# Optimization experiments

Measured on AMD Instinct MI355X. Metric: run time of the kernel, lower is better.

## Reference

```python
"""One inference step (DEPTH layers) of a hybrid decoder with parallel head groups.

Each layer (shared residual stream, sandwich RMSNorm around every sub-layer):
  h = x + 1/2 * postnorm(SwiGLU_1(prenorm(x)))                 # macaron half-step FFN
  n = prenorm(h);  [b_a | c_a | h_a | u | v] = n @ W_in       # ONE combined input projection
    group A (short gated conv, 8 channel groups x 64):  y_a = b_a * causal_dwconv3(c_a * h_a)
    group B (chunked gMLP spatial gating, 8 heads x 64): y_b = u * (tril(W_s[h]) @ rmsnorm(v) + b_s[h])
                                                          over 128-position chunks
  h = h + postnorm(concat(rmsnorm(y_a), rmsnorm(y_b)) @ W_out)  # ONE output projection
  h = h + 1/2 * postnorm(SwiGLU_2(prenorm(h)))
  h = h + norm(sigmoid(h @ W_pg) * (p[i] @ W_pp))              # per-layer input embedding

Inputs:
  x_prompt (BATCH, SEQ, D_MODEL), x_sample (DEC_BATCH, DEC_SEQ, D_MODEL)
  p_prompt (DEPTH, BATCH, SEQ, PLE_DIM), p_sample (DEPTH, DEC_BATCH, DEC_SEQ, PLE_DIM)
  state_conv (DEPTH, DEC_BATCH, CONV_K-1, CONV_DIM): last 2 conv-input rows (c_a*h_a) of each running sequence
  weights stacked with a leading DEPTH axis.
The chunk mixer needs no state input: PAST_LEN is a multiple of CHUNK, so the sample tokens begin a new chunk.

Output tuple:
  y_prompt           (BATCH, SEQ, D_MODEL)
  y_sample           (DEC_BATCH, DEC_SEQ, D_MODEL)
  new_conv_prompt    (DEPTH, BATCH, CONV_K-1, CONV_DIM)
  new_conv_sample    (DEPTH, DEC_BATCH, CONV_K-1, CONV_DIM)
  chunk_v_prompt     (DEPTH, BATCH, n_cur(SEQ), HEADS_B, HEAD_DIM_B)        normalised v rows of the current chunk
  chunk_v_sample     (DEPTH, DEC_BATCH, n_cur(DEC_SEQ), HEADS_B, HEAD_DIM_B)
  with n_cur(L) = ((L - 1) % CHUNK) + 1.
"""
import jax, jax.numpy as jnp
from jax import lax

D_MODEL = 1024
BATCH = 8
SEQ = 2048
DEPTH = 1
DEC_BATCH = 128
DEC_SEQ = 8

MIX_WIDTH = D_MODEL
CONV_DIM = MIX_WIDTH // 2
CONV_K = 3
HEADS_B = 8
HEAD_DIM_B = (MIX_WIDTH - CONV_DIM) // HEADS_B
CHUNK_DIM = HEADS_B * HEAD_DIM_B
CHUNK = 128
D_FF = ((8 * D_MODEL // 3 + 127) // 128) * 128
PLE_DIM = 256
IN_COLS = 3 * CONV_DIM + 2 * CHUNK_DIM
EPS = 1e-6


def rmsnorm(x, g):
    xf = x.astype(jnp.float32)
    y = xf * lax.rsqrt(jnp.mean(xf * xf, axis=-1, keepdims=True) + EPS)
    return (y * g.astype(jnp.float32)).astype(x.dtype)


def swiglu(x, w_gate, w_up, w_down):
    return (jax.nn.silu(x @ w_gate) * (x @ w_up)) @ w_down


def causal_dwconv(prev, z, w):
    L = z.shape[1]
    full = jnp.concatenate([prev, z], axis=1)
    y = sum(w[k] * full[:, k:k + L] for k in range(CONV_K))
    return y, full[:, full.shape[1] - (CONV_K - 1):]


def chunk_spatial_mix(v, w_s, b_s):
    B, L, H, D = v.shape
    n_chunks = -(-L // CHUNK)
    pad = n_chunks * CHUNK - L
    vp = jnp.pad(v, ((0, 0), (0, pad), (0, 0), (0, 0))).reshape(B, n_chunks, CHUNK, H, D)
    causal = jnp.tril(jnp.ones((CHUNK, CHUNK), dtype=bool))
    wm = jnp.where(causal[None], w_s, jnp.zeros_like(w_s))
    out = jnp.einsum('hts,bcshd->bcthd', wm, vp) + b_s.T[None, None, :, :, None]
    return out.reshape(B, n_chunks * CHUNK, H, D)[:, :L]


def layer(x, p_emb, conv_prev,
          ffn1_pre_g, ffn1_post_g, ffn1_w_gate, ffn1_w_up, ffn1_w_down,
          mix_pre_g, mix_post_g, w_in, conv_w, v_norm_g, w_s, b_s, out_g_a, out_g_b, w_out,
          ffn2_pre_g, ffn2_post_g, ffn2_w_gate, ffn2_w_up, ffn2_w_down,
          ple_w_gate, ple_w_proj, ple_post_g):
    B, L, _ = x.shape
    h = x + 0.5 * rmsnorm(swiglu(rmsnorm(x, ffn1_pre_g), ffn1_w_gate, ffn1_w_up, ffn1_w_down), ffn1_post_g)
    n = rmsnorm(h, mix_pre_g)
    proj = n @ w_in
    o = 0
    b_a = proj[..., o:o + CONV_DIM]; o += CONV_DIM
    c_a = proj[..., o:o + CONV_DIM]; o += CONV_DIM
    h_a = proj[..., o:o + CONV_DIM]; o += CONV_DIM
    u = proj[..., o:o + CHUNK_DIM]; o += CHUNK_DIM
    v = proj[..., o:o + CHUNK_DIM]
    conv_out, new_conv = causal_dwconv(conv_prev, c_a * h_a, conv_w)
    y_a = b_a * conv_out
    v_n = rmsnorm(v.reshape(B, L, HEADS_B, HEAD_DIM_B), v_norm_g)
    mixed = chunk_spatial_mix(v_n, w_s, b_s)
    y_b = (u.reshape(B, L, HEADS_B, HEAD_DIM_B) * mixed).reshape(B, L, CHUNK_DIM)
    n_cur = ((L - 1) % CHUNK) + 1
    v_cur = v_n[:, L - n_cur:]
    y = jnp.concatenate([rmsnorm(y_a, out_g_a), rmsnorm(y_b, out_g_b)], axis=-1) @ w_out
    h = h + rmsnorm(y, mix_post_g)
    h = h + 0.5 * rmsnorm(swiglu(rmsnorm(h, ffn2_pre_g), ffn2_w_gate, ffn2_w_up, ffn2_w_down), ffn2_post_g)
    gate = jax.nn.sigmoid(h @ ple_w_gate)
    h = h + rmsnorm(gate * (p_emb @ ple_w_proj), ple_post_g)
    return h, new_conv, v_cur


def setup_inputs(seed: int = 0) -> dict:
    key = jax.random.key(seed)
    ks = iter(jax.random.split(key, 40))
    f32 = jnp.float32

    def nrm(shape, scale):
        return jax.random.normal(next(ks), shape, f32) * scale

    def gain(shape):
        return 1.0 + 0.05 * jax.random.normal(next(ks), shape, f32)

    d = {}
    d["x_prompt"] = nrm((BATCH, SEQ, D_MODEL), 1.0)
    d["x_sample"] = nrm((DEC_BATCH, DEC_SEQ, D_MODEL), 1.0)
    d["p_prompt"] = nrm((DEPTH, BATCH, SEQ, PLE_DIM), 1.0)
    d["p_sample"] = nrm((DEPTH, DEC_BATCH, DEC_SEQ, PLE_DIM), 1.0)
    d["state_conv"] = nrm((DEPTH, DEC_BATCH, CONV_K - 1, CONV_DIM), 1.0)
    d["ffn1_pre_g"] = gain((DEPTH, D_MODEL))
    d["ffn1_post_g"] = gain((DEPTH, D_MODEL))
    d["ffn1_w_gate"] = nrm((DEPTH, D_MODEL, D_FF), D_MODEL ** -0.5)
    d["ffn1_w_up"] = nrm((DEPTH, D_MODEL, D_FF), D_MODEL ** -0.5)
    d["ffn1_w_down"] = nrm((DEPTH, D_FF, D_MODEL), D_FF ** -0.5)
    d["mix_pre_g"] = gain((DEPTH, D_MODEL))
    d["mix_post_g"] = gain((DEPTH, D_MODEL))
    d["w_in"] = nrm((DEPTH, D_MODEL, IN_COLS), D_MODEL ** -0.5)
    d["conv_w"] = nrm((DEPTH, CONV_K, CONV_DIM), CONV_K ** -0.5)
    d["v_norm_g"] = gain((DEPTH, HEADS_B, HEAD_DIM_B))
    d["w_s"] = nrm((DEPTH, HEADS_B, CHUNK, CHUNK), CHUNK ** -0.5)
    d["b_s"] = 1.0 + nrm((DEPTH, HEADS_B, CHUNK), 0.1)
    d["out_g_a"] = gain((DEPTH, CONV_DIM))
    d["out_g_b"] = gain((DEPTH, CHUNK_DIM))
    d["w_out"] = nrm((DEPTH, MIX_WIDTH, D_MODEL), MIX_WIDTH ** -0.5)
    d["ffn2_pre_g"] = gain((DEPTH, D_MODEL))
    d["ffn2_post_g"] = gain((DEPTH, D_MODEL))
    d["ffn2_w_gate"] = nrm((DEPTH, D_MODEL, D_FF), D_MODEL ** -0.5)
    d["ffn2_w_up"] = nrm((DEPTH, D_MODEL, D_FF), D_MODEL ** -0.5)
    d["ffn2_w_down"] = nrm((DEPTH, D_FF, D_MODEL), D_FF ** -0.5)
    d["ple_w_gate"] = nrm((DEPTH, D_MODEL, D_MODEL), D_MODEL ** -0.5)
    d["ple_w_proj"] = nrm((DEPTH, PLE_DIM, D_MODEL), PLE_DIM ** -0.5)
    d["ple_post_g"] = gain((DEPTH, D_MODEL))
    return d


def reference(x_prompt, x_sample, p_prompt, p_sample, state_conv,
              ffn1_pre_g, ffn1_post_g, ffn1_w_gate, ffn1_w_up, ffn1_w_down,
              mix_pre_g, mix_post_g, w_in, conv_w, v_norm_g, w_s, b_s, out_g_a, out_g_b, w_out,
              ffn2_pre_g, ffn2_post_g, ffn2_w_gate, ffn2_w_up, ffn2_w_down,
              ple_w_gate, ple_w_proj, ple_post_g):
    hp, hs = x_prompt, x_sample
    conv_p_list, conv_s_list, vp_list, vs_list = [], [], [], []
    for i in range(DEPTH):
        w = (ffn1_pre_g[i], ffn1_post_g[i], ffn1_w_gate[i], ffn1_w_up[i], ffn1_w_down[i],
             mix_pre_g[i], mix_post_g[i], w_in[i], conv_w[i], v_norm_g[i], w_s[i], b_s[i],
             out_g_a[i], out_g_b[i], w_out[i],
             ffn2_pre_g[i], ffn2_post_g[i], ffn2_w_gate[i], ffn2_w_up[i], ffn2_w_down[i],
             ple_w_gate[i], ple_w_proj[i], ple_post_g[i])
        zeros_prev = jnp.zeros((hp.shape[0], CONV_K - 1, CONV_DIM), hp.dtype)
        hp, conv_p, v_p = layer(hp, p_prompt[i], zeros_prev, *w)
        hs, conv_s, v_s = layer(hs, p_sample[i], state_conv[i].astype(hs.dtype), *w)
        conv_p_list.append(conv_p)
        conv_s_list.append(conv_s)
        vp_list.append(v_p)
        vs_list.append(v_s)
    new_conv_prompt = jnp.stack(conv_p_list)
    new_conv_sample = jnp.stack(conv_s_list)
    chunk_v_prompt = jnp.stack(vp_list)
    chunk_v_sample = jnp.stack(vs_list)
    return (hp, hs, new_conv_prompt, new_conv_sample, chunk_v_prompt, chunk_v_sample)
```

## Files before the change

### kernel.hip

```cpp
#include <hip/hip_runtime.h>
#include <hip/hip_cooperative_groups.h>
#include <cstdio>
#include <cstdint>
namespace cg = cooperative_groups;
#define MK_DUP 0u
namespace pg8 {
#define PG8_LAS __attribute__((address_space(3)))
typedef unsigned short bf16_t;
typedef short bf16x8 __attribute__((ext_vector_type(8)));
typedef float f32x4 __attribute__((ext_vector_type(4)));
typedef unsigned u32x4 __attribute__((ext_vector_type(4)));
constexpr int BM = 256, BK = 64, HALF = 128, HTB = HALF * BK * 2  , STAGE_BYTES = 8 * HTB, NXCD = 8, WGM = 8;

__host__ __device__ __forceinline__ int lds_byte(int r, int c) { const int st = (r >> 4) * 2 + (c >> 5), rr = r & 15, cc = c & 31, ob = rr * 64 + cc * 2; return st * 1024 + (ob ^ (((ob >> 9) & 1) << 5)); }
__host__ __device__ __forceinline__ void stage_rc(int b, int& R, int& C) { const int st = b / 1024, sb = b % 1024, swz = sb ^ (((sb >> 9) & 1) << 5); R = (st >> 1) * 16 + swz / 64; C = (st & 1) * 32 + (swz % 64) / 2; }
__host__ __device__ __forceinline__ int perm32(int rho) { const int n = rho >> 4, i = rho & 15; return 8 * (i >> 2) + 4 * n + (i & 3); }

struct Unit { int pm, pn, ks; };
struct Gemm { const bf16_t* A; const bf16_t* Bt; int ld, K; };

struct StaticOrder {
    int nM, nN, nwg, G, c;
    __host__ __device__ void init(int M, int N, int G_, int c_) { nM = M / BM; nN = N / BM; nwg = nM * nN; G = G_; c = c_; }
    __host__ __device__ bool next(int i, Unit& u) const {
        const long L = (long)i * G + c; if (L >= nwg) return false;
        int wgid = (int)L; { const int q = nwg / NXCD, r = nwg % NXCD, xcd = wgid % NXCD, off = wgid / NXCD; wgid = (xcd < r ? xcd * (q + 1) : r * (q + 1) + (xcd - r) * q) + off; }
        const int nig = WGM * nN, gid = wgid / nig, fm = gid * WGM, gsz = (nM - fm) < WGM ? (nM - fm) : WGM;
        u.pm = fm + ((wgid % nig) % gsz); u.pn = (wgid % nig) / gsz; u.ks = 0; return true;
    }
    __device__ __forceinline__ void a_ready(const Unit&) const {}
    __device__ __forceinline__ void done(const Unit&) const {}
};
struct SubOrder {
    int pm0, npm, nN, nsl, G, c;
    __host__ __device__ bool next(int i, Unit& u) const {
        const int L = i * G + c; if (c < 0 || L >= npm * nN * nsl) return false;
        const int t = L / nsl; u.ks = L - t * nsl; u.pn = t % nN; u.pm = pm0 + t / nN; return true;
    }
    __device__ __forceinline__ void a_ready(const Unit&) const {}
    __device__ __forceinline__ void done(const Unit&) const {}
};
typedef unsigned u32x2 __attribute__((ext_vector_type(2)));

__device__ __forceinline__ unsigned cvt_pk_bf16(float lo, float hi) { unsigned r; asm("v_cvt_pk_bf16_f32 %0, %1, %2" : "=v"(r) : "v"(lo), "v"(hi)); return r; }
__device__ __forceinline__ float sigmoid_f(float x) { return __builtin_amdgcn_rcpf(1.0f + __builtin_amdgcn_exp2f(x * -1.44269504089f)); }

struct EpiF32 {
    static constexpr bool PERM = false, AFTER_DRAIN = false;
    float* C; int ldc;
    __device__ __forceinline__ void operator()(const f32x4 (&acc)[2][2][4][2], const Unit& u, int wr, int wc, int fr, int fq) const {
        const int row0 = u.pm * BM + wr * 64 + fr, col0 = u.pn * BM + wc * 32 + 4 * fq;
#pragma unroll
        for (int ai = 0; ai < 2; ++ai)
#pragma unroll
            for (int m = 0; m < 4; ++m) { float* rowp = C + (size_t)(row0 + ai * HALF + m * 16) * ldc + col0;
#pragma unroll
                for (int bj = 0; bj < 2; ++bj)
#pragma unroll
                    for (int n = 0; n < 2; ++n) *(f32x4*)(rowp + bj * HALF + n * 16) = acc[ai][bj][m][n]; }
    }
};
struct EpiPle {
    static constexpr bool PERM = false, AFTER_DRAIN = false;
    bf16_t* T; const float* P; int ldc;
    __device__ __forceinline__ void operator()(const f32x4 (&acc)[2][2][4][2], const Unit& u, int wr, int wc, int fr, int fq) const {
        const int row0 = u.pm * BM + wr * 64 + fr, col0 = u.pn * BM + wc * 32 + 4 * fq;
#pragma unroll
        for (int ai = 0; ai < 2; ++ai)
#pragma unroll
            for (int m = 0; m < 4; ++m) { const size_t off = (size_t)(row0 + ai * HALF + m * 16) * ldc + col0;
#pragma unroll
                for (int bj = 0; bj < 2; ++bj)
#pragma unroll
                    for (int n = 0; n < 2; ++n) { const f32x4 p = *(const f32x4*)(P + off + bj * HALF + n * 16); const f32x4 a = acc[ai][bj][m][n];
                        u32x2 w; w.x = cvt_pk_bf16(sigmoid_f(a.x) * p.x, sigmoid_f(a.y) * p.y); w.y = cvt_pk_bf16(sigmoid_f(a.z) * p.z, sigmoid_f(a.w) * p.w);
                        *(u32x2*)(T + off + bj * HALF + n * 16) = w; } }
    }
};
struct EpiF32Slab {
    static constexpr bool PERM = false, AFTER_DRAIN = false;
    float* base; int pm0;
    __device__ __forceinline__ void operator()(const f32x4 (&acc)[2][2][4][2], const Unit& u, int wr, int wc, int fr, int fq) const {
        const int row0 = (u.pm - pm0) * BM + wr * 64 + fr, col0 = u.pn * BM + wc * 32 + 4 * fq;
        float* C = base + ((size_t)u.ks << 20);
#pragma unroll
        for (int ai = 0; ai < 2; ++ai)
#pragma unroll
            for (int m = 0; m < 4; ++m) { float* rowp = C + (size_t)(row0 + ai * HALF + m * 16) * 1024 + col0;
#pragma unroll
                for (int bj = 0; bj < 2; ++bj)
#pragma unroll
                    for (int n = 0; n < 2; ++n) *(f32x4*)(rowp + bj * HALF + n * 16) = acc[ai][bj][m][n]; }
    }
};
struct EpiBf16 {
    static constexpr bool PERM = true, AFTER_DRAIN = false;
    bf16_t* O; int ldc;
    __device__ __forceinline__ void operator()(const f32x4 (&acc)[2][2][4][2], const Unit& u, int wr, int wc, int fr, int fq) const {
        const int row0 = u.pm * BM + wr * 64 + fr, col0 = u.pn * BM + wc * 32 + 8 * fq;
#pragma unroll
        for (int ai = 0; ai < 2; ++ai)
#pragma unroll
            for (int m = 0; m < 4; ++m) { bf16_t* rowp = O + (size_t)(row0 + ai * HALF + m * 16) * ldc + col0;
#pragma unroll
                for (int bj = 0; bj < 2; ++bj) { const f32x4 v0 = acc[ai][bj][m][0], v1 = acc[ai][bj][m][1];
                    u32x4 w; w.x = cvt_pk_bf16(v0[0], v0[1]); w.y = cvt_pk_bf16(v0[2], v0[3]); w.z = cvt_pk_bf16(v1[0], v1[1]); w.w = cvt_pk_bf16(v1[2], v1[3]);
                    *(u32x4*)(rowp + bj * HALF) = w; } }
    }
};
struct EpiSwiglu {
    static constexpr bool PERM = true, AFTER_DRAIN = false;
    bf16_t* O; int ldc;
    __device__ __forceinline__ void operator()(const f32x4 (&acc)[2][2][4][2], const Unit& u, int wr, int wc, int fr, int fq) const {
        const int row0 = u.pm * BM + wr * 64 + fr, col0 = u.pn * HALF + wc * 32 + 8 * fq;
#pragma unroll
        for (int ai = 0; ai < 2; ++ai)
#pragma unroll
            for (int m = 0; m < 4; ++m) { bf16_t* rowp = O + (size_t)(row0 + ai * HALF + m * 16) * ldc + col0;
                const f32x4 g0 = acc[ai][0][m][0], g1 = acc[ai][0][m][1], u0 = acc[ai][1][m][0], u1 = acc[ai][1][m][1];
                f32x4 v0, v1;
#pragma unroll
                for (int j = 0; j < 4; ++j) { v0[j] = g0[j] * sigmoid_f(g0[j]) * u0[j]; v1[j] = g1[j] * sigmoid_f(g1[j]) * u1[j]; }
                u32x4 w; w.x = cvt_pk_bf16(v0[0], v0[1]); w.y = cvt_pk_bf16(v0[2], v0[3]); w.z = cvt_pk_bf16(v1[0], v1[1]); w.w = cvt_pk_bf16(v1[2], v1[3]);
                *(u32x4*)rowp = w; }
    }
};

template <class Epi, class Sched, bool ALIGN_EPI = false, bool SP2 = false>
__device__ __forceinline__ void gemm_phase(PG8_LAS unsigned char* lds, const Gemm g, const Sched& S, const Epi& E) {
    const int tid = threadIdx.x, wid = __builtin_amdgcn_readfirstlane(tid >> 6), lane = tid & 63, wr = wid >> 2, wc = wid & 3, fr = lane & 15, fq = lane >> 4;
    const int K = g.K, nt = K / BK;
    unsigned voffA[2], voffB[2];
#pragma unroll
    for (int i = 0; i < 2; ++i) { int R, C; stage_rc(tid * 16 + i * 8192, R, C); const int Rb = Epi::PERM ? ((R & ~31) + perm32(R & 31)) : R;
        voffA[i] = (unsigned)(R * g.ld + C) * 2u; voffB[i] = (unsigned)(Rb * g.ld + C) * 2u; }
    const size_t kstep = (size_t)(BK * 2);
    const size_t hstepA = (size_t)HALF * g.ld * 2, hstepB = hstepA;
    const size_t kslice = (size_t)K * 2;
    const unsigned ldsw = (unsigned)wid * 1024u;
    const int aoff = lds_byte(wr * 64 + fr, fq * 8), boff = lds_byte(wc * 32 + fr, fq * 8);
#define PG8_SA(b, h) (((b) * 2 + (h)) * HTB)
#define PG8_SB(b, h) ((4 + (b) * 2 + (h)) * HTB)
#define PG8_STAGE(bufoff, gbase, voff) do { _Pragma("unroll") for (int _i = 0; _i < 2; ++_i) \
        __builtin_amdgcn_global_load_lds((const unsigned*)((const char*)(gbase) + (voff)[_i]), (PG8_LAS unsigned*)(lds + (bufoff) + ldsw + _i * 8192), 16, 0, 0); } while (0)
#define PG8_LDA(dst, b, h) do { _Pragma("unroll") for (int m = 0; m < 4; ++m) _Pragma("unroll") for (int k = 0; k < 2; ++k) dst[m][k] = *(const PG8_LAS bf16x8*)(lds + PG8_SA(b, h) + aoff + m * 2048 + k * 1024); } while (0)
#define PG8_LDB(dst, b, h) do { _Pragma("unroll") for (int n = 0; n < 2; ++n) _Pragma("unroll") for (int k = 0; k < 2; ++k) dst[n][k] = *(const PG8_LAS bf16x8*)(lds + PG8_SB(b, h) + boff + n * 2048 + k * 1024); } while (0)
#define PG8_MMA(ai, bj, At, Bt) do { __builtin_amdgcn_s_setprio(1); _Pragma("unroll") for (int m = 0; m < 4; ++m) _Pragma("unroll") for (int n = 0; n < 2; ++n) _Pragma("unroll") for (int k = 0; k < 2; ++k) \
        acc[ai][bj][m][n] = __builtin_amdgcn_mfma_f32_16x16x32_bf16(Bt[n][k], At[m][k], acc[ai][bj][m][n], 0, 0, 0); __builtin_amdgcn_s_setprio(0); } while (0)
#define PG8_WAIT_V(n) asm volatile("s_waitcnt vmcnt(" #n ")" ::: "memory")
#define PG8_WAIT_L(n) asm volatile("s_waitcnt lgkmcnt(" #n ")" ::: "memory")
#define PG8_BAR __builtin_amdgcn_s_barrier()
#define PG8_SCHED __builtin_amdgcn_sched_barrier(0)
    Unit cur, nxt; int ui = 0;
    if (!S.next(0, cur)) return;
    f32x4 acc[2][2][4][2];
#pragma unroll
    for (int a = 0; a < 2; ++a)
#pragma unroll
        for (int b = 0; b < 2; ++b)
#pragma unroll
            for (int m = 0; m < 4; ++m)
#pragma unroll
                for (int n = 0; n < 2; ++n) acc[a][b][m][n] = (f32x4){0.f, 0.f, 0.f, 0.f};
    bf16x8 At[4][2], B0[2][2], B1[2][2];
    const char* cA = (const char*)g.A + (size_t)cur.pm * 2 * hstepA + (size_t)cur.ks * kslice; const char* cB = (const char*)g.Bt + (size_t)cur.pn * 2 * hstepB + (size_t)cur.ks * kslice;
    S.a_ready(cur);
    if constexpr (SP2) {
        PG8_STAGE(PG8_SB(0, 0), cB, voffB); PG8_STAGE(PG8_SB(0, 1), cB + hstepB, voffB); PG8_STAGE(PG8_SA(0, 0), cA, voffA); PG8_STAGE(PG8_SA(0, 1), cA + hstepA, voffA);
        if (wr == 1) PG8_BAR;
        PG8_WAIT_V(2); PG8_BAR;
        PG8_STAGE(PG8_SB(1, 0), cB + kstep, voffB); PG8_STAGE(PG8_SA(1, 0), cA + kstep, voffA); PG8_STAGE(PG8_SB(1, 1), cB + hstepB + kstep, voffB);
        PG8_WAIT_V(6); PG8_BAR;
    } else {
        PG8_STAGE(PG8_SB(0, 0), cB, voffB); PG8_STAGE(PG8_SA(0, 0), cA, voffA); PG8_STAGE(PG8_SB(0, 1), cB + hstepB, voffB); PG8_STAGE(PG8_SA(0, 1), cA + hstepA, voffA);
        if (wr == 1) PG8_BAR;
        PG8_WAIT_V(4); PG8_BAR;
        PG8_STAGE(PG8_SB(1, 0), cB + kstep, voffB); PG8_STAGE(PG8_SA(1, 0), cA + kstep, voffA); PG8_STAGE(PG8_SB(1, 1), cB + hstepB + kstep, voffB);
        PG8_WAIT_V(6); PG8_BAR;
    }
    for (;;) {
        const bool has_next = S.next(ui + 1, nxt);
        const char* nA = has_next ? (const char*)g.A + (size_t)nxt.pm * 2 * hstepA + (size_t)nxt.ks * kslice : cA; const char* nB = has_next ? (const char*)g.Bt + (size_t)nxt.pn * 2 * hstepB + (size_t)nxt.ks * kslice : cB;
        for (int t = 0; t < nt; t += 2) {
            const bool last = (t == nt - 2);
            const char* a1 = cA + (size_t)(t + 1) * kstep;
            const char* a2 = last ? nA : cA + (size_t)(t + 2) * kstep; const char* b2 = last ? nB : cB + (size_t)(t + 2) * kstep;
            const char* a3 = a2 + kstep; const char* b3 = b2 + kstep;
            if (last && has_next) S.a_ready(nxt);
            if constexpr (SP2) {
            PG8_LDB(B0, 0, 0); PG8_LDB(B1, 0, 1); PG8_SCHED; PG8_LDA(At, 0, 0); PG8_STAGE(PG8_SA(1, 1), a1 + hstepA, voffA);
            PG8_WAIT_V(8); PG8_WAIT_L(0); PG8_BAR; PG8_MMA(0, 0, At, B0); PG8_MMA(0, 1, At, B1); PG8_BAR; PG8_SCHED;
            PG8_LDA(At, 0, 1); PG8_STAGE(PG8_SB(0, 0), b2, voffB); PG8_STAGE(PG8_SB(0, 1), b2 + hstepB, voffB); PG8_STAGE(PG8_SA(0, 0), a2, voffA);
            PG8_WAIT_V(8); PG8_WAIT_L(0); PG8_BAR; PG8_MMA(1, 0, At, B0); PG8_MMA(1, 1, At, B1); PG8_BAR; PG8_SCHED;
            PG8_LDB(B0, 1, 0); PG8_LDB(B1, 1, 1); PG8_SCHED; PG8_LDA(At, 1, 0); PG8_STAGE(PG8_SA(0, 1), a2 + hstepA, voffA);
            PG8_WAIT_V(8); PG8_WAIT_L(0); PG8_BAR; PG8_MMA(0, 0, At, B0); PG8_MMA(0, 1, At, B1); PG8_BAR; PG8_SCHED;
            PG8_LDA(At, 1, 1); PG8_STAGE(PG8_SB(1, 0), b3, voffB); PG8_STAGE(PG8_SB(1, 1), b3 + hstepB, voffB); PG8_STAGE(PG8_SA(1, 0), a3, voffA);
            PG8_WAIT_V(8); PG8_WAIT_L(0); PG8_BAR; PG8_MMA(1, 0, At, B0); PG8_MMA(1, 1, At, B1); PG8_BAR; PG8_SCHED;
            } else {
            PG8_LDB(B0, 0, 0); PG8_SCHED; PG8_LDA(At, 0, 0); PG8_STAGE(PG8_SA(1, 1), a1 + hstepA, voffA);
            PG8_WAIT_L(8); PG8_BAR; PG8_WAIT_L(0); PG8_MMA(0, 0, At, B0); PG8_BAR; PG8_SCHED;
            PG8_LDB(B1, 0, 1); PG8_STAGE(PG8_SB(0, 0), b2, voffB);
            PG8_BAR; PG8_WAIT_L(0); PG8_MMA(0, 1, At, B1); PG8_BAR;
            PG8_LDA(At, 0, 1); PG8_STAGE(PG8_SA(0, 0), a2, voffA);
            PG8_BAR; PG8_WAIT_L(0); PG8_MMA(1, 0, At, B0); PG8_BAR; PG8_SCHED;
            PG8_STAGE(PG8_SB(0, 1), b2 + hstepB, voffB);
            PG8_WAIT_V(6); PG8_BAR; PG8_MMA(1, 1, At, B1); PG8_BAR;
            PG8_LDB(B0, 1, 0); PG8_SCHED; PG8_LDA(At, 1, 0); PG8_STAGE(PG8_SA(0, 1), a2 + hstepA, voffA);
            PG8_WAIT_L(8); PG8_BAR; PG8_WAIT_L(0); PG8_MMA(0, 0, At, B0); PG8_BAR; PG8_SCHED;
            PG8_LDB(B1, 1, 1); PG8_STAGE(PG8_SB(1, 0), b3, voffB);
            PG8_BAR; PG8_WAIT_L(0); PG8_MMA(0, 1, At, B1); PG8_BAR;
            PG8_LDA(At, 1, 1); PG8_STAGE(PG8_SA(1, 0), a3, voffA);
            PG8_BAR; PG8_WAIT_L(0); PG8_MMA(1, 0, At, B0); PG8_BAR; PG8_SCHED;
            PG8_STAGE(PG8_SB(1, 1), b3 + hstepB, voffB);
            PG8_WAIT_V(6); PG8_BAR; PG8_MMA(1, 1, At, B1); PG8_BAR;
            }
        }
        if constexpr (ALIGN_EPI) { if (wr == 0) PG8_BAR; }
        if constexpr (!Epi::AFTER_DRAIN) { E(acc, cur, wr, wc, fr, fq); S.done(cur); }
        if (!has_next) break;
#pragma unroll
        for (int a = 0; a < 2; ++a)
#pragma unroll
            for (int b = 0; b < 2; ++b)
#pragma unroll
                for (int m = 0; m < 4; ++m)
#pragma unroll
                    for (int n = 0; n < 2; ++n) acc[a][b][m][n] = (f32x4){0.f, 0.f, 0.f, 0.f};
        cur = nxt; cA = nA; cB = nB; ++ui;
        if constexpr (ALIGN_EPI) { if (wr == 1) PG8_BAR; }
    }
    PG8_WAIT_V(0);
    if constexpr (!ALIGN_EPI) { if (wr == 0) PG8_BAR; }
    PG8_BAR;
    if constexpr (Epi::AFTER_DRAIN) { E.fused(acc, cur, wr, wc, fr, fq, lds, wid, lane); S.done(cur); }
#undef PG8_SA
#undef PG8_SB
#undef PG8_STAGE
#undef PG8_LDA
#undef PG8_LDB
#undef PG8_MMA
#undef PG8_WAIT_V
#undef PG8_WAIT_L
#undef PG8_BAR
#undef PG8_SCHED
}
}

using pg8::bf16_t; using pg8::bf16x8; using pg8::f32x4; using pg8::u32x4; using pg8::u32x2; using pg8::cvt_pk_bf16;
#define LAS __attribute__((address_space(3)))
#define XB_TMO      128
#define XB_XCNT(j)  (256  + 64 * (j))
#define XB_XSUB(j)  (1280 + 64 * (j))
#define XB_XGEN(j)  (2304 + 64 * (j))
#define XB_TOP      3328
#define XB_TOPGEN   3392
#define XCD_BAR_WORDS 3456
#define XB_SPIN_CAP (1u << 18)

__device__ __forceinline__ unsigned xb_ld(unsigned* p)              { return __hip_atomic_load(p, __ATOMIC_RELAXED, __HIP_MEMORY_SCOPE_AGENT); }
__device__ __forceinline__ unsigned xb_add(unsigned* p, unsigned v) { return __hip_atomic_fetch_add(p, v, __ATOMIC_RELAXED, __HIP_MEMORY_SCOPE_AGENT); }
__device__ __forceinline__ unsigned xb_xcc_id() { return (unsigned)__builtin_amdgcn_s_getreg((3 << 11) | 20) & 0xFu; }
#define XB_SPIN(cond, bar) do { unsigned _sp = 0; while (cond) { __builtin_amdgcn_s_sleep(1); \
    if ((++_sp & 255u) == 0u) { if (xb_ld(&(bar)[XB_TMO])) break; if (_sp > XB_SPIN_CAP) { atomicAdd(&(bar)[XB_TMO], 1u); break; } } } } while (0)

struct XcdBarrier {
    unsigned* bar; unsigned x;
    volatile LAS unsigned* st;
};

__device__ __forceinline__ XcdBarrier xcd_barrier_post(unsigned* bar, volatile LAS unsigned* st) {
    XcdBarrier b; b.bar = bar; b.x = xb_xcc_id(); b.st = st;
    if (threadIdx.x == 0) (void)xb_add(&bar[XB_XCNT(b.x)], 1u);
    return b;
}
__device__ __forceinline__ void xcd_barrier_complete(unsigned* bar, unsigned x, unsigned& nloc, unsigned& nx) {
    const unsigned G = gridDim.x * gridDim.y * gridDim.z;
    unsigned sum, cnt, mine, sp = 0u;
    for (;;) {
        sum = 0u; cnt = 0u; mine = 0u;
#pragma unroll
        for (unsigned j = 0; j < 16; ++j) { const unsigned c = xb_ld(&bar[XB_XCNT(j)]); sum += c; cnt += (c > 0u) ? 1u : 0u; mine = (j == x) ? c : mine; }
        if (sum == G) break;
        __builtin_amdgcn_s_sleep(1);
        if ((++sp & 255u) == 0u) { if (xb_ld(&bar[XB_TMO])) break; if (sp > XB_SPIN_CAP) { atomicAdd(&bar[XB_TMO], 1u); break; } }
    }
    nloc = mine > 0u ? mine : 1u; nx = cnt > 0u ? cnt : 1u;
}

__device__ __forceinline__ void xcd_barrier(const XcdBarrier& b) {
    asm volatile("s_waitcnt vmcnt(0)" ::: "memory");
    __syncthreads();
    if (threadIdx.x == 0) {
        unsigned* bar = b.bar;
        __builtin_amdgcn_s_waitcnt(0);
        unsigned nloc = b.st[0], nx = b.st[1];
        if (nloc == 0u) { xcd_barrier_complete(bar, b.x, nloc, nx); b.st[0] = nloc; b.st[1] = nx; }
        const unsigned old = xb_add(&bar[XB_XSUB(b.x)], 1u);
        const unsigned gen = old / nloc;
        if (old + 1u == (gen + 1u) * nloc) {
            __builtin_amdgcn_fence(__ATOMIC_RELEASE, "agent");
            asm volatile("s_waitcnt vmcnt(0)" ::: "memory");
            const unsigned og = xb_add(&bar[XB_TOP], 1u);
            const unsigned tg = og / nx;
            if (og + 1u == (tg + 1u) * nx) xb_add(&bar[XB_TOPGEN], 1u);
            else XB_SPIN(xb_ld(&bar[XB_TOPGEN]) == tg, bar);
            __builtin_amdgcn_fence(__ATOMIC_ACQUIRE, "agent");
            xb_add(&bar[XB_XGEN(b.x)], 1u);
            asm volatile("s_waitcnt vmcnt(0)" ::: "memory");
        } else {
            XB_SPIN(xb_ld(&bar[XB_XGEN(b.x)]) == gen, bar);
            __builtin_amdgcn_fence(__ATOMIC_ACQUIRE, "agent");
            asm volatile("s_waitcnt vmcnt(0)" ::: "memory");
        }
    }
    __syncthreads();
}


#ifndef MK_DUP
#define MK_DUP 0u
#endif
#ifndef MK_COOP
#define MK_COOP 1
#endif
constexpr int M_ = 17408, MP_ = 16384, DM = 1024, FF = 2816, NGU = 5632, NIN = 2560, PLE = 256;
constexpr float EPS_ = 1e-6f;
constexpr int LDS_BYTES = 147456;
constexpr int NPHASE = 14;
constexpr size_t WS_WGU1 = 0;
constexpr size_t WS_WD1 = WS_WGU1 + (size_t)NGU * DM * 2;
constexpr size_t WS_WIN = WS_WD1 + (size_t)DM * FF * 2;
constexpr size_t WS_WOUT = WS_WIN + (size_t)NIN * DM * 2;
constexpr size_t WS_WGU2 = WS_WOUT + (size_t)DM * DM * 2;
constexpr size_t WS_WD2 = WS_WGU2 + (size_t)NGU * DM * 2;
constexpr size_t WS_WPG = WS_WD2 + (size_t)DM * FF * 2;
constexpr size_t WS_WPP = WS_WPG + (size_t)DM * DM * 2;
constexpr size_t WS_XN = WS_WPP + (size_t)DM * PLE * 2;
constexpr size_t WS_ACT = WS_XN + (size_t)M_ * DM * 2;
constexpr size_t WS_D = WS_ACT + (size_t)M_ * FF * 2;
constexpr size_t WS_SLAB = WS_D + (size_t)M_ * DM * 2;
constexpr size_t WS_END = WS_SLAB + (size_t)11 * 1024 * 1024 * 4;
constexpr size_t WS_BAR = WS_END;
constexpr size_t WS_TOTAL = WS_BAR + (size_t)XCD_BAR_WORDS * 4;
constexpr size_t WS_PROJ = WS_ACT;
constexpr size_t WS_PP = WS_ACT;
constexpr size_t WS_PB = WS_ACT + (size_t)M_ * DM * 4;
static_assert(WS_PB + (size_t)M_ * PLE * 2 <= WS_D, "aliases fit");
constexpr size_t OUT_NCP = 17825792, OUT_NCS = 17833984, OUT_CVP = 17965056, OUT_CVS = 18489344;

struct Args { const float* in[28]; float* out; unsigned char* ws; int ph_lo, ph_hi; };

__device__ __forceinline__ float wave_sum(float v) {
#pragma unroll
    for (int o = 1; o < 64; o <<= 1) v += __shfl_xor(v, o);
    return v;
}
__device__ __forceinline__ float bf_lo(unsigned w) { return __uint_as_float(w << 16); }
__device__ __forceinline__ float bf_hi(unsigned w) { return __uint_as_float(w & 0xffff0000u); }
__device__ __forceinline__ float dot4(f32x4 a) { return (a.x * a.x + a.y * a.y) + (a.z * a.z + a.w * a.w); }
#define LDS_WAIT() asm volatile("s_waitcnt lgkmcnt(0)" ::: "memory")

__device__ __forceinline__ void transpose_item(const float* __restrict__ W, int K, int N, bf16_t* __restrict__ WT, int k0, int n0, int drow0, LAS float* scr, int lane) {
#pragma unroll 8
    for (int i = 0; i < 32; ++i) { const int kk = 2 * i + (lane >> 5); scr[kk * 33 + (lane & 31)] = W[(size_t)(k0 + kk) * N + n0 + (lane & 31)]; }
    LDS_WAIT();
    const int c = lane & 7;
#pragma unroll
    for (int j = 0; j < 4; ++j) { const int n = (lane >> 3) + 8 * j; const LAS float* s = scr + (8 * c) * 33 + n;
        u32x4 o; o.x = cvt_pk_bf16(s[0 * 33], s[1 * 33]); o.y = cvt_pk_bf16(s[2 * 33], s[3 * 33]); o.z = cvt_pk_bf16(s[4 * 33], s[5 * 33]); o.w = cvt_pk_bf16(s[6 * 33], s[7 * 33]);
        *(u32x4*)(WT + (size_t)(drow0 + n) * K + k0 + 8 * c) = o; }
    LDS_WAIT();
}

__device__ __forceinline__ f32x4 bf4(unsigned a, unsigned b) { return (f32x4){bf_lo(a), bf_hi(a), bf_lo(b), bf_hi(b)}; }
template <int MODE>
__device__ __forceinline__ void rowpass(const bf16_t* __restrict__ dbuf, const float* __restrict__ slab, int nsl, const float* __restrict__ pp, const float* resP, const float* resS, float* hout, bf16_t* __restrict__ xn,
                                        const float* __restrict__ gpost, float sc, const float* __restrict__ gnext, int gw, int NGW, int lane) {
    f32x4 gp[4], gn[4];
#pragma unroll
    for (int j = 0; j < 4; ++j) { gp[j] = (MODE & 1) ? ((const f32x4*)gpost)[lane + 64 * j] : (f32x4){0.f, 0.f, 0.f, 0.f}; gn[j] = (MODE & 4) ? ((const f32x4*)gnext)[lane + 64 * j] : (f32x4){0.f, 0.f, 0.f, 0.f}; }
    for (int m = gw; m < M_; m += NGW) {
        const float* rrow = (m < MP_) ? resP + (size_t)m * DM : resS + (size_t)(m - MP_) * DM;
        f32x4 h[4];
#pragma unroll
        for (int j = 0; j < 4; ++j) h[j] = ((const f32x4*)rrow)[lane + 64 * j];
        if (MODE & 1) {
            f32x4 d[4]; float ss = 0.f;
            if (m < MP_) { const u32x2* dr = (const u32x2*)(dbuf + (size_t)m * DM) + lane;
#pragma unroll
                for (int j = 0; j < 4; ++j) { const u32x2 w = dr[64 * j]; d[j] = bf4(w.x, w.y); } }
            else { const f32x4* sr = (const f32x4*)(slab + (size_t)(m - MP_) * DM) + lane;
#pragma unroll
                for (int j = 0; j < 4; ++j) d[j] = sr[64 * j];
                for (int s = 1; s < nsl; ++s) { sr += (1 << 18);
#pragma unroll
                    for (int j = 0; j < 4; ++j) d[j] += sr[64 * j]; }
                if (MODE & 16) { const f32x4* pr = (const f32x4*)(pp + (size_t)m * DM) + lane;
#pragma unroll
                    for (int j = 0; j < 4; ++j) { const f32x4 p = pr[64 * j]; d[j].x = pg8::sigmoid_f(d[j].x) * p.x; d[j].y = pg8::sigmoid_f(d[j].y) * p.y; d[j].z = pg8::sigmoid_f(d[j].z) * p.z; d[j].w = pg8::sigmoid_f(d[j].w) * p.w; } } }
#pragma unroll
            for (int j = 0; j < 4; ++j) ss += dot4(d[j]);
            const float rs = sc * rsqrtf(wave_sum(ss) * (1.0f / DM) + EPS_);
#pragma unroll
            for (int j = 0; j < 4; ++j) h[j] += d[j] * rs * gp[j];
        }
        if (MODE & 2) { f32x4* ho = (f32x4*)(hout + (size_t)m * DM) + lane;
#pragma unroll
            for (int j = 0; j < 4; ++j) ho[64 * j] = h[j]; }
        if (MODE & 4) {
            float s2 = 0.f;
#pragma unroll
            for (int j = 0; j < 4; ++j) s2 += dot4(h[j]);
            const float rs2 = rsqrtf(wave_sum(s2) * (1.0f / DM) + EPS_);
            u32x2* o = (u32x2*)(xn + (size_t)m * DM) + lane;
#pragma unroll
            for (int j = 0; j < 4; ++j) { const f32x4 v = h[j] * rs2 * gn[j]; u32x2 w; w.x = cvt_pk_bf16(v.x, v.y); w.y = cvt_pk_bf16(v.z, v.w); o[64 * j] = w; }
        } else if (MODE & 8) {
            u32x2* o = (u32x2*)(xn + (size_t)m * DM) + lane;
#pragma unroll
            for (int j = 0; j < 4; ++j) { const f32x4 v = h[j]; u32x2 w; w.x = cvt_pk_bf16(v.x, v.y); w.y = cvt_pk_bf16(v.z, v.w); o[64 * j] = w; }
        }
    }
}

__device__ __forceinline__ void mixer_phase(const Args& a, LAS unsigned char* lds, const bf16_t* __restrict__ PROJ, bf16_t* __restrict__ YC, int wave, int lane) {
    constexpr int VP = 272;
    LAS float* part = (LAS float*)(lds + 512 * VP);
    const int fr = lane & 15, fq = lane >> 4;
    const float* __restrict__ wsm = a.in[15]; const float* __restrict__ bsm = a.in[16];
    float* out = a.out;
    for (int u = blockIdx.x; u < 272; u += gridDim.x) {
        const bool samp = (u >= 256);
        const int R0 = u * 64;
        int s0 = 0, t0 = 0;
        if (!samp) { s0 = (u & 31) * 64; t0 = s0 & 127; }
        const int CB = R0 - t0, kext = t0 + 64;
        {
            const f32x4 vg0 = *(const f32x4*)(a.in[14] + lane * 8), vg1 = *(const f32x4*)(a.in[14] + lane * 8 + 4);
            for (int s = wave; s < kext; s += 8) {
                const int row = CB + s;
                const u32x4 raw = *(const u32x4*)(PROJ + (size_t)row * NIN + 2048 + lane * 8);
                f32x4 v0 = bf4(raw.x, raw.y), v1 = bf4(raw.z, raw.w);
                float ss = dot4(v0) + dot4(v1);
                ss += __shfl_xor(ss, 1); ss += __shfl_xor(ss, 2); ss += __shfl_xor(ss, 4);
                const float rs = rsqrtf(ss * (1.0f / 64.0f) + EPS_);
                v0 = v0 * rs * vg0; v1 = v1 * rs * vg1;
                LAS bf16_t* dst = (LAS bf16_t*)(lds + (lane * 8) * VP + s * 2);
                const unsigned p0 = cvt_pk_bf16(v0.x, v0.y), p1 = cvt_pk_bf16(v0.z, v0.w), p2 = cvt_pk_bf16(v1.x, v1.y), p3 = cvt_pk_bf16(v1.z, v1.w);
                dst[0 * (VP / 2)] = (bf16_t)(p0 & 0xffffu); dst[1 * (VP / 2)] = (bf16_t)(p0 >> 16);
                dst[2 * (VP / 2)] = (bf16_t)(p1 & 0xffffu); dst[3 * (VP / 2)] = (bf16_t)(p1 >> 16);
                dst[4 * (VP / 2)] = (bf16_t)(p2 & 0xffffu); dst[5 * (VP / 2)] = (bf16_t)(p2 >> 16);
                dst[6 * (VP / 2)] = (bf16_t)(p3 & 0xffffu); dst[7 * (VP / 2)] = (bf16_t)(p3 >> 16);
                if (s >= t0) {
                    if (samp) { float* o = out + OUT_CVS + (size_t)(row - MP_) * 512 + lane * 8; *(f32x4*)o = v0; *(f32x4*)(o + 4) = v1; }
                    else if (s0 - t0 == 1920) { float* o = out + OUT_CVP + (size_t)((u >> 5) * 128 + s) * 512 + lane * 8; *(f32x4*)o = v0; *(f32x4*)(o + 4) = v1; }
                }
            }
        }
        __syncthreads();
        const int h = wave;
        f32x4 acc[4][4];
#pragma unroll
        for (int i = 0; i < 4; ++i)
#pragma unroll
            for (int j = 0; j < 4; ++j) acc[i][j] = (f32x4){0.f, 0.f, 0.f, 0.f};
        const int nkb = kext >> 5;
        for (int kb = 0; kb < nkb; ++kb) {
            bf16x8 af[4];
#pragma unroll
            for (int tb = 0; tb < 4; ++tb) {
                f32x4 w0, w1; int lim;
                if (!samp) { const int tt = t0 + tb * 16 + fr, sb = kb * 32 + fq * 8; const float* wp = wsm + (size_t)(h * 128 + tt) * 128 + sb;
                    w0 = *(const f32x4*)wp; w1 = *(const f32x4*)(wp + 4); lim = tt - sb; }
                else { const int tt = fr & 7; const float* wp = wsm + (size_t)(h * 128 + tt) * 128;
                    w0 = *(const f32x4*)wp; w1 = *(const f32x4*)(wp + 4); lim = ((kb * 4 + fq) == (tb * 2 + (fr >> 3))) ? tt : -1; }
                w0.x = (0 <= lim) ? w0.x : 0.f; w0.y = (1 <= lim) ? w0.y : 0.f; w0.z = (2 <= lim) ? w0.z : 0.f; w0.w = (3 <= lim) ? w0.w : 0.f;
                w1.x = (4 <= lim) ? w1.x : 0.f; w1.y = (5 <= lim) ? w1.y : 0.f; w1.z = (6 <= lim) ? w1.z : 0.f; w1.w = (7 <= lim) ? w1.w : 0.f;
                u32x4 pk; pk.x = cvt_pk_bf16(w0.x, w0.y); pk.y = cvt_pk_bf16(w0.z, w0.w); pk.z = cvt_pk_bf16(w1.x, w1.y); pk.w = cvt_pk_bf16(w1.z, w1.w);
                af[tb] = __builtin_bit_cast(bf16x8, pk);
            }
#pragma unroll
            for (int db = 0; db < 4; ++db) {
                const bf16x8 bfv = *(const LAS bf16x8*)(lds + (h * 64 + db * 16 + fr) * VP + (kb * 32 + fq * 8) * 2);
#pragma unroll
                for (int tb = 0; tb < 4; ++tb) acc[tb][db] = __builtin_amdgcn_mfma_f32_16x16x32_bf16(bfv, af[tb], acc[tb][db], 0, 0, 0);
            }
        }
#pragma unroll
        for (int tb = 0; tb < 4; ++tb) {
            const int t = tb * 16 + fr; const int tt = samp ? (fr & 7) : (t0 + t); const float bias = bsm[h * 128 + tt];
            const bf16_t* up = PROJ + (size_t)(R0 + t) * NIN + 1536 + h * 64 + fq * 4;
            float s = 0.f;
#pragma unroll
            for (int db = 0; db < 4; ++db) { const u32x2 ur = *(const u32x2*)(up + db * 16); const f32x4 uu = bf4(ur.x, ur.y);
                const f32x4 y = uu * (acc[tb][db] + bias); acc[tb][db] = y; s += dot4(y); }
            s += __shfl_xor(s, 16); s += __shfl_xor(s, 32);
            if (fq == 0) part[h * 64 + t] = s;
        }
        __syncthreads();
#pragma unroll
        for (int tb = 0; tb < 4; ++tb) {
            const int t = tb * 16 + fr; float tot = 0.f;
#pragma unroll
            for (int hh = 0; hh < 8; ++hh) tot += part[hh * 64 + t];
            const float rs = rsqrtf(tot * (1.0f / 512.0f) + EPS_);
            bf16_t* yp = YC + (size_t)(R0 + t) * DM + 512 + h * 64 + fq * 4;
#pragma unroll
            for (int db = 0; db < 4; ++db) { const f32x4 gb = *(const f32x4*)(a.in[18] + h * 64 + db * 16 + fq * 4); const f32x4 y = acc[tb][db] * rs * gb;
                u32x2 w; w.x = cvt_pk_bf16(y.x, y.y); w.y = cvt_pk_bf16(y.z, y.w); *(u32x2*)(yp + db * 16) = w; }
        }
        {
            const int c0 = lane * 8; const float* cw = a.in[13];
            const f32x4 w0a = *(const f32x4*)(cw + c0), w0b = *(const f32x4*)(cw + c0 + 4), w1a = *(const f32x4*)(cw + 512 + c0), w1b = *(const f32x4*)(cw + 512 + c0 + 4),
                        w2a = *(const f32x4*)(cw + 1024 + c0), w2b = *(const f32x4*)(cw + 1024 + c0 + 4);
            const f32x4 gaa = *(const f32x4*)(a.in[17] + c0), gab = *(const f32x4*)(a.in[17] + c0 + 4);
            f32x4 zp2a = {0.f, 0.f, 0.f, 0.f}, zp2b = zp2a, zp1a = zp2a, zp1b = zp2a;
            const int rb = R0 + wave * 8; const int sb_ = (u - 256) * 8 + wave;
            if (samp) { const float* st = a.in[4] + (size_t)sb_ * 1024 + c0; zp2a = *(const f32x4*)st; zp2b = *(const f32x4*)(st + 4); zp1a = *(const f32x4*)(st + 512); zp1b = *(const f32x4*)(st + 516); }
            else if (s0 + wave * 8 > 0) {
                const bf16_t* p2 = PROJ + (size_t)(rb - 2) * NIN + c0; const bf16_t* p1 = p2 + NIN;
                const u32x4 c2 = *(const u32x4*)(p2 + 512), h2 = *(const u32x4*)(p2 + 1024), c1 = *(const u32x4*)(p1 + 512), h1 = *(const u32x4*)(p1 + 1024);
                zp2a = bf4(c2.x, c2.y) * bf4(h2.x, h2.y); zp2b = bf4(c2.z, c2.w) * bf4(h2.z, h2.w); zp1a = bf4(c1.x, c1.y) * bf4(h1.x, h1.y); zp1b = bf4(c1.z, c1.w) * bf4(h1.z, h1.w);
            }
            f32x4 ya[8], yb[8]; float ss[8];
#pragma unroll
            for (int i = 0; i < 8; ++i) {
                const bf16_t* pr = PROJ + (size_t)(rb + i) * NIN + c0;
                const u32x4 braw = *(const u32x4*)pr, craw = *(const u32x4*)(pr + 512), hraw = *(const u32x4*)(pr + 1024);
                const f32x4 za = bf4(craw.x, craw.y) * bf4(hraw.x, hraw.y), zb = bf4(craw.z, craw.w) * bf4(hraw.z, hraw.w);
                const f32x4 ca = w0a * zp2a + w1a * zp1a + w2a * za, cb = w0b * zp2b + w1b * zp1b + w2b * zb;
                ya[i] = bf4(braw.x, braw.y) * ca; yb[i] = bf4(braw.z, braw.w) * cb;
                ss[i] = wave_sum(dot4(ya[i]) + dot4(yb[i]));
                if (i >= 6) {
                    if (samp) { float* o = out + OUT_NCS + ((size_t)sb_ * 2 + (i - 6)) * 512 + c0; *(f32x4*)o = za; *(f32x4*)(o + 4) = zb; }
                    else if ((u & 31) == 31 && wave == 7) { float* o = out + OUT_NCP + ((size_t)(u >> 5) * 2 + (i - 6)) * 512 + c0; *(f32x4*)o = za; *(f32x4*)(o + 4) = zb; }
                }
                zp2a = zp1a; zp2b = zp1b; zp1a = za; zp1b = zb;
            }
#pragma unroll
            for (int i = 0; i < 8; ++i) {
                const float rs = rsqrtf(ss[i] * (1.0f / 512.0f) + EPS_);
                const f32x4 y0 = ya[i] * rs * gaa, y1 = yb[i] * rs * gab;
                u32x4 w; w.x = cvt_pk_bf16(y0.x, y0.y); w.y = cvt_pk_bf16(y0.z, y0.w); w.z = cvt_pk_bf16(y1.x, y1.y); w.w = cvt_pk_bf16(y1.z, y1.w);
                *(u32x4*)(YC + (size_t)(rb + i) * DM + c0) = w;
            }
        }
        __syncthreads();
    }
}

__device__ __forceinline__ int fresh_tid() { int t = threadIdx.x; asm volatile("" : "+v"(t)); return t; }
template <bool COOP>
__global__ void __launch_bounds__(512, 2) fwd_kernel(Args a) {
    extern __shared__ __attribute__((aligned(16))) unsigned char lds_raw[];
    LAS unsigned char* lds = (LAS unsigned char*)lds_raw;
    const int tid = threadIdx.x;
    const int G = gridDim.x, NGW = G * 8;
#define LANE_ (fresh_tid() & 63)
#define WAVE_ (__builtin_amdgcn_readfirstlane(fresh_tid() >> 6))
#define GW_ ((int)blockIdx.x * 8 + WAVE_)
    unsigned char* ws = a.ws;
    bf16_t* WGU1 = (bf16_t*)(ws + WS_WGU1); bf16_t* WD1 = (bf16_t*)(ws + WS_WD1); bf16_t* WIN = (bf16_t*)(ws + WS_WIN); bf16_t* WOUT = (bf16_t*)(ws + WS_WOUT);
    bf16_t* WGU2 = (bf16_t*)(ws + WS_WGU2); bf16_t* WD2 = (bf16_t*)(ws + WS_WD2); bf16_t* WPG = (bf16_t*)(ws + WS_WPG); bf16_t* WPP = (bf16_t*)(ws + WS_WPP);
    bf16_t* XN = (bf16_t*)(ws + WS_XN); bf16_t* ACT = (bf16_t*)(ws + WS_ACT); bf16_t* PROJ = (bf16_t*)(ws + WS_PROJ); bf16_t* PB = (bf16_t*)(ws + WS_PB);
    bf16_t* DB = (bf16_t*)(ws + WS_D); float* SLAB = (float*)(ws + WS_SLAB); float* PP = (float*)(ws + WS_PP);
    float* H = a.out;
#define IN(k) (a.ph_lo <= (k) && (k) < a.ph_hi)
#define REP(k) for (int rep_ = 0; rep_ < (((MK_DUP >> (k)) & 1u) ? 2 : 1); ++rep_)
    XcdBarrier bar; bar.bar = (unsigned*)(ws + WS_BAR); bar.x = 0; bar.st = nullptr;
    if (COOP) {
        volatile LAS unsigned* st = (volatile LAS unsigned*)(lds + LDS_BYTES - 16);
        if (tid < 4) st[tid] = 0u;
        __syncthreads();
        bar = xcd_barrier_post((unsigned*)(ws + WS_BAR), st);
        if (a.ph_lo < 0) cg::this_grid().sync();
    }
#define SEAM(k) do { if (COOP && IN(k) && IN((k) + 1)) xcd_barrier(bar); } while (0)

    if (IN(0)) REP(0) {
        const int lane = LANE_, wave = WAVE_, gw = GW_; LAS float* scr = (LAS float*)(lds + wave * 8448);
        constexpr int I_G = (DM / 64) * (FF / 32), I_D = (FF / 64) * (DM / 32), I_IN = (DM / 64) * (NIN / 32), I_O = (DM / 64) * (DM / 32), I_PP = (PLE / 64) * (DM / 32);
        constexpr int NITEMS = 4 * I_G + 2 * I_D + I_IN + 2 * I_O + I_PP;
        for (int it = gw; it < NITEMS; it += NGW) {
            int r = it; const float* W; int K, N; bf16_t* WT; int mode = 0;
            if (r < I_G) { W = a.in[7]; K = DM; N = FF; WT = WGU1; mode = 1; }
            else if ((r -= I_G) < I_G) { W = a.in[8]; K = DM; N = FF; WT = WGU1; mode = 2; }
            else if ((r -= I_G) < I_G) { W = a.in[22]; K = DM; N = FF; WT = WGU2; mode = 1; }
            else if ((r -= I_G) < I_G) { W = a.in[23]; K = DM; N = FF; WT = WGU2; mode = 2; }
            else if ((r -= I_G) < I_D) { W = a.in[9]; K = FF; N = DM; WT = WD1; }
            else if ((r -= I_D) < I_D) { W = a.in[24]; K = FF; N = DM; WT = WD2; }
            else if ((r -= I_D) < I_IN) { W = a.in[12]; K = DM; N = NIN; WT = WIN; }
            else if ((r -= I_IN) < I_O) { W = a.in[19]; K = DM; N = DM; WT = WOUT; }
            else if ((r -= I_O) < I_O) { W = a.in[25]; K = DM; N = DM; WT = WPG; }
            else { r -= I_O; W = a.in[26]; K = PLE; N = DM; WT = WPP; }
            const int nblk = N / 32, kb = r / nblk, nb = r % nblk, k0 = 64 * kb, n0 = 32 * nb;
            int drow0 = n0; if (mode) drow0 = (n0 >> 7) * 256 + (n0 & 127) + (mode == 2 ? 128 : 0);
            transpose_item(W, K, N, WT, k0, n0, drow0, scr, lane);
        }
        rowpass<4>(nullptr, nullptr, 0, nullptr, a.in[0], a.in[1], nullptr, XN, nullptr, 0.f, a.in[5], gw, NGW, lane);
    }
    SEAM(0);
    const int bid = (int)blockIdx.x;
#define GEMM_FULL(EPI, Aop, Bop, KK, MM, NN, ...) do { pg8::Gemm g_{Aop, Bop, KK, KK}; pg8::StaticOrder S_; S_.init(MM, NN, G, bid); pg8::EPI E_{__VA_ARGS__}; \
        pg8::gemm_phase<pg8::EPI, pg8::StaticOrder, true, true>(lds, g_, S_, E_); } while (0)
#define GEMM_SPLIT(Aop, Bop, KK, NSL, ROT) do { pg8::Gemm g_{Aop, Bop, KK, 256}; pg8::SubOrder S_{64, 4, 4, NSL, G, (bid + (ROT)) % G}; pg8::EpiF32Slab E_{SLAB, 64}; \
        pg8::gemm_phase<pg8::EpiF32Slab, pg8::SubOrder, true, true>(lds, g_, S_, E_); } while (0)
    if (IN(1)) REP(1) GEMM_FULL(EpiSwiglu, XN, WGU1, DM, M_, NGU, ACT, FF);
    SEAM(1);
    if (IN(2)) REP(2) { GEMM_FULL(EpiBf16, ACT, WD1, FF, MP_, DM, DB, DM); GEMM_SPLIT(ACT, WD1, FF, 11, 0); }
    SEAM(2);
    if (IN(3)) REP(3) rowpass<1 | 2 | 4>(DB, SLAB, 11, nullptr, a.in[0], a.in[1], H, XN, a.in[6], 0.5f, a.in[10], GW_, NGW, LANE_);
    SEAM(3);
    if (IN(4)) REP(4) GEMM_FULL(EpiBf16, XN, WIN, DM, M_, NIN, PROJ, NIN);
    SEAM(4);
    if (IN(5)) REP(5) mixer_phase(a, lds, PROJ, XN, WAVE_, LANE_);
    SEAM(5);
    if (IN(6)) REP(6) { GEMM_FULL(EpiBf16, XN, WOUT, DM, MP_, DM, DB, DM); GEMM_SPLIT(XN, WOUT, DM, 4, 0); }
    SEAM(6);
    if (IN(7)) rowpass<1 | 2 | 4>(DB, SLAB, 4, nullptr, H, H + (size_t)MP_ * DM, H, XN, a.in[11], 1.0f, a.in[20], GW_, NGW, LANE_);
    SEAM(7);
    if (IN(8)) REP(8) GEMM_FULL(EpiSwiglu, XN, WGU2, DM, M_, NGU, ACT, FF);
    SEAM(8);
    if (IN(9)) REP(9) { GEMM_FULL(EpiBf16, ACT, WD2, FF, MP_, DM, DB, DM); GEMM_SPLIT(ACT, WD2, FF, 11, 0); }
    SEAM(9);
    if (IN(10)) {
        rowpass<1 | 2 | 8>(DB, SLAB, 11, nullptr, H, H + (size_t)MP_ * DM, H, XN, a.in[21], 0.5f, nullptr, GW_, NGW, LANE_);
        const int lane = LANE_, gw = GW_;
        for (int m = gw; m < M_; m += NGW) { const float* pr = (m < MP_) ? a.in[2] + (size_t)m * PLE : a.in[3] + (size_t)(m - MP_) * PLE;
            const f32x4 v = ((const f32x4*)pr)[lane]; u32x2 w; w.x = cvt_pk_bf16(v.x, v.y); w.y = cvt_pk_bf16(v.z, v.w); ((u32x2*)(PB + (size_t)m * PLE))[lane] = w; }
    }
    SEAM(10);
    if (IN(11)) REP(11) { GEMM_FULL(EpiF32, PB, WPP, PLE, MP_, DM, PP, DM);
        { pg8::Gemm g_{PB, WPP, PLE, PLE}; pg8::SubOrder S_{64, 4, 4, 1, G, (bid >= 64 && bid < 80) ? bid - 64 : -1}; pg8::EpiF32 E_{PP, DM};
          pg8::gemm_phase<pg8::EpiF32, pg8::SubOrder, true, true>(lds, g_, S_, E_); } }
    if (IN(12)) REP(12) { GEMM_FULL(EpiPle, XN, WPG, DM, MP_, DM, DB, PP, DM); GEMM_SPLIT(XN, WPG, DM, 4, 0); }
    SEAM(12);
    if (IN(13)) rowpass<1 | 2 | 16>(DB, SLAB, 4, PP, H, H + (size_t)MP_ * DM, H, nullptr, a.in[27], 1.0f, nullptr, GW_, NGW, LANE_);
#undef IN
#undef SEAM
}

extern "C" void kernel_launch(void* const* d_in, const int* in_sizes, int n_in, void* d_out, int out_size, void* d_ws, size_t ws_size, hipStream_t stream) {
    static int grid = 0;
    if (grid == 0) {
        if (n_in != 28 || out_size != 19013632 || ws_size < WS_TOTAL) { fprintf(stderr, "kernel_launch: unexpected shapes: n_in %d out %d ws %zu (need %zu)\n", n_in, out_size, ws_size, (size_t)WS_TOTAL); grid = -1; return; }
        int dev = 0, cus = 0, per_cu = 0;
        if (hipGetDevice(&dev) != hipSuccess || hipDeviceGetAttribute(&cus, hipDeviceAttributeMultiprocessorCount, dev) != hipSuccess) { fprintf(stderr, "kernel_launch: device query failed\n"); grid = -1; return; }
        if (hipFuncSetAttribute((const void*)fwd_kernel<true>, hipFuncAttributeMaxDynamicSharedMemorySize, LDS_BYTES) != hipSuccess ||
            hipFuncSetAttribute((const void*)fwd_kernel<false>, hipFuncAttributeMaxDynamicSharedMemorySize, LDS_BYTES) != hipSuccess) { fprintf(stderr, "kernel_launch: hipFuncSetAttribute failed\n"); grid = -1; return; }
        if (hipOccupancyMaxActiveBlocksPerMultiprocessor(&per_cu, (const void*)fwd_kernel<true>, 512, LDS_BYTES) != hipSuccess || per_cu < 1) { fprintf(stderr, "kernel_launch: occupancy query says %d blocks per CU\n", per_cu); per_cu = 1; }
        (void)hipGetLastError();
        grid = cus * per_cu;
        fprintf(stderr, "kernel_launch: grid %d (cus %d x %d)\n", grid, cus, per_cu);
    }
    if (grid < 0) return;
    Args a{};
    for (int i = 0; i < 28; ++i) a.in[i] = (const float*)d_in[i];
    a.out = (float*)d_out; a.ws = (unsigned char*)d_ws;
#if MK_COOP
    if (hipMemsetAsync((char*)d_ws + WS_BAR, 0, (size_t)XCD_BAR_WORDS * 4, stream) != hipSuccess) { fprintf(stderr, "kernel_launch: memset of the barrier words failed\n"); return; }
    a.ph_lo = 0; a.ph_hi = NPHASE;
    void* args[] = {&a};
    const hipError_t e = hipLaunchCooperativeKernel((const void*)fwd_kernel<true>, dim3(grid), dim3(512), args, LDS_BYTES, stream);
    if (e != hipSuccess) fprintf(stderr, "kernel_launch: cooperative launch failed: %s (grid %d)\n", hipGetErrorString(e), grid);
#else
    for (int p = 0; p < NPHASE; ++p) { a.ph_lo = p; a.ph_hi = p + 1; hipLaunchKernelGGL(fwd_kernel<false>, dim3(grid), dim3(512), LDS_BYTES, stream, a); }
#endif
}
```

Measured before the change: 1.060 ms.

## Fold prenorm gains into weights, keep residual in bf16, batch rowpass loads

The prenorm gain vectors are multiplied into the transposed weights, and the per-row rsqrt is saved so GEMM epilogues apply it. That removes the separately normalized XN activation. The residual stream is stored in bf16 (HB) instead of fp32 H, which cuts rowpass traffic. Rowpass now processes four rows per iteration to overlap loads, and the mixer is restructured with preloaded weight fragments and a larger LDS layout. Split-K slabs are relocated into aliased buffers. The change risks precision loss from the bf16 residual and adds register pressure.

```diff
diff --git a/kernel.hip b/kernel.hip
--- a/kernel.hip
+++ b/kernel.hip
@@ -79,10 +79,10 @@
 };
 struct EpiF32Slab {
     static constexpr bool PERM = false, AFTER_DRAIN = false;
-    float* base; int pm0;
+    float* base0; float* base1; int n0; int pm0;
     __device__ __forceinline__ void operator()(const f32x4 (&acc)[2][2][4][2], const Unit& u, int wr, int wc, int fr, int fq) const {
         const int row0 = (u.pm - pm0) * BM + wr * 64 + fr, col0 = u.pn * BM + wc * 32 + 4 * fq;
-        float* C = base + ((size_t)u.ks << 20);
+        float* C = (u.ks < n0) ? base0 + ((size_t)u.ks << 20) : base1 + ((size_t)(u.ks - n0) << 20);
 #pragma unroll
         for (int ai = 0; ai < 2; ++ai)
 #pragma unroll
@@ -95,29 +95,29 @@
 };
 struct EpiBf16 {
     static constexpr bool PERM = true, AFTER_DRAIN = false;
-    bf16_t* O; int ldc;
+    bf16_t* O; int ldc; const float* rs;
     __device__ __forceinline__ void operator()(const f32x4 (&acc)[2][2][4][2], const Unit& u, int wr, int wc, int fr, int fq) const {
         const int row0 = u.pm * BM + wr * 64 + fr, col0 = u.pn * BM + wc * 32 + 8 * fq;
 #pragma unroll
         for (int ai = 0; ai < 2; ++ai)
 #pragma unroll
-            for (int m = 0; m < 4; ++m) { bf16_t* rowp = O + (size_t)(row0 + ai * HALF + m * 16) * ldc + col0;
-#pragma unroll
-                for (int bj = 0; bj < 2; ++bj) { const f32x4 v0 = acc[ai][bj][m][0], v1 = acc[ai][bj][m][1];
+            for (int m = 0; m < 4; ++m) { const int row = row0 + ai * HALF + m * 16; bf16_t* rowp = O + (size_t)row * ldc + col0; const float r = rs ? rs[row] : 1.0f;
+#pragma unroll
+                for (int bj = 0; bj < 2; ++bj) { const f32x4 v0 = acc[ai][bj][m][0] * r, v1 = acc[ai][bj][m][1] * r;
                     u32x4 w; w.x = cvt_pk_bf16(v0[0], v0[1]); w.y = cvt_pk_bf16(v0[2], v0[3]); w.z = cvt_pk_bf16(v1[0], v1[1]); w.w = cvt_pk_bf16(v1[2], v1[3]);
                     *(u32x4*)(rowp + bj * HALF) = w; } }
     }
 };
 struct EpiSwiglu {
     static constexpr bool PERM = true, AFTER_DRAIN = false;
-    bf16_t* O; int ldc;
+    bf16_t* O; int ldc; const float* rs;
     __device__ __forceinline__ void operator()(const f32x4 (&acc)[2][2][4][2], const Unit& u, int wr, int wc, int fr, int fq) const {
         const int row0 = u.pm * BM + wr * 64 + fr, col0 = u.pn * HALF + wc * 32 + 8 * fq;
 #pragma unroll
         for (int ai = 0; ai < 2; ++ai)
 #pragma unroll
-            for (int m = 0; m < 4; ++m) { bf16_t* rowp = O + (size_t)(row0 + ai * HALF + m * 16) * ldc + col0;
-                const f32x4 g0 = acc[ai][0][m][0], g1 = acc[ai][0][m][1], u0 = acc[ai][1][m][0], u1 = acc[ai][1][m][1];
+            for (int m = 0; m < 4; ++m) { const int row = row0 + ai * HALF + m * 16; bf16_t* rowp = O + (size_t)row * ldc + col0; const float r = rs[row];
+                const f32x4 g0 = acc[ai][0][m][0] * r, g1 = acc[ai][0][m][1] * r, u0 = acc[ai][1][m][0] * r, u1 = acc[ai][1][m][1] * r;
                 f32x4 v0, v1;
 #pragma unroll
                 for (int j = 0; j < 4; ++j) { v0[j] = g0[j] * sigmoid_f(g0[j]) * u0[j]; v1[j] = g1[j] * sigmoid_f(g1[j]) * u1[j]; }
@@ -335,17 +335,20 @@
 constexpr size_t WS_WD2 = WS_WGU2 + (size_t)NGU * DM * 2;
 constexpr size_t WS_WPG = WS_WD2 + (size_t)DM * FF * 2;
 constexpr size_t WS_WPP = WS_WPG + (size_t)DM * DM * 2;
-constexpr size_t WS_XN = WS_WPP + (size_t)DM * PLE * 2;
-constexpr size_t WS_ACT = WS_XN + (size_t)M_ * DM * 2;
+constexpr size_t WS_YC = WS_WPP + (size_t)DM * PLE * 2;
+constexpr size_t WS_ACT = WS_YC + (size_t)M_ * DM * 2;
 constexpr size_t WS_D = WS_ACT + (size_t)M_ * FF * 2;
-constexpr size_t WS_SLAB = WS_D + (size_t)M_ * DM * 2;
-constexpr size_t WS_END = WS_SLAB + (size_t)11 * 1024 * 1024 * 4;
+constexpr size_t WS_HB = WS_D + (size_t)M_ * DM * 2;
+constexpr size_t WS_SLAB2 = WS_HB + (size_t)M_ * DM * 2;
+constexpr size_t WS_RS = WS_SLAB2 + (size_t)3 * 1024 * 1024 * 4;
+constexpr size_t WS_END = WS_RS + (size_t)M_ * 4;
 constexpr size_t WS_BAR = WS_END;
 constexpr size_t WS_TOTAL = WS_BAR + (size_t)XCD_BAR_WORDS * 4;
 constexpr size_t WS_PROJ = WS_ACT;
 constexpr size_t WS_PP = WS_ACT;
 constexpr size_t WS_PB = WS_ACT + (size_t)M_ * DM * 4;
-static_assert(WS_PB + (size_t)M_ * PLE * 2 <= WS_D, "aliases fit");
+constexpr size_t WS_SLAB4 = WS_PB + (size_t)M_ * PLE * 2;
+static_assert(WS_SLAB4 + (size_t)4 * 1024 * 1024 * 4 <= WS_D, "aliases fit");
 constexpr size_t OUT_NCP = 17825792, OUT_NCS = 17833984, OUT_CVP = 17965056, OUT_CVS = 18489344;
 
 struct Args { const float* in[28]; float* out; unsigned char* ws; int ph_lo, ph_hi; };
@@ -360,9 +363,12 @@
 __device__ __forceinline__ float dot4(f32x4 a) { return (a.x * a.x + a.y * a.y) + (a.z * a.z + a.w * a.w); }
 #define LDS_WAIT() asm volatile("s_waitcnt lgkmcnt(0)" ::: "memory")
 
-__device__ __forceinline__ void transpose_item(const float* __restrict__ W, int K, int N, bf16_t* __restrict__ WT, int k0, int n0, int drow0, LAS float* scr, int lane) {
-#pragma unroll 8
-    for (int i = 0; i < 32; ++i) { const int kk = 2 * i + (lane >> 5); scr[kk * 33 + (lane & 31)] = W[(size_t)(k0 + kk) * N + n0 + (lane & 31)]; }
+__device__ __forceinline__ void transpose_item(const float* __restrict__ W, int K, int N, bf16_t* __restrict__ WT, int k0, int n0, int drow0, LAS float* scr, int lane, const float* __restrict__ gk) {
+    float g8[8]; f32x4 v8[8];
+#pragma unroll
+    for (int i = 0; i < 8; ++i) { const int kk = 8 * i + (lane >> 3); v8[i] = *(const f32x4*)(W + (size_t)(k0 + kk) * N + n0 + (lane & 7) * 4); g8[i] = gk ? gk[k0 + kk] : 1.0f; }
+#pragma unroll
+    for (int i = 0; i < 8; ++i) { const int kk = 8 * i + (lane >> 3); LAS float* d = scr + kk * 33 + (lane & 7) * 4; const f32x4 v = v8[i] * g8[i]; d[0] = v.x; d[1] = v.y; d[2] = v.z; d[3] = v.w; }
     LDS_WAIT();
     const int c = lane & 7;
 #pragma unroll
@@ -374,58 +380,86 @@
 
 __device__ __forceinline__ f32x4 bf4(unsigned a, unsigned b) { return (f32x4){bf_lo(a), bf_hi(a), bf_lo(b), bf_hi(b)}; }
 template <int MODE>
-__device__ __forceinline__ void rowpass(const bf16_t* __restrict__ dbuf, const float* __restrict__ slab, int nsl, const float* __restrict__ pp, const float* resP, const float* resS, float* hout, bf16_t* __restrict__ xn,
-                                        const float* __restrict__ gpost, float sc, const float* __restrict__ gnext, int gw, int NGW, int lane) {
-    f32x4 gp[4], gn[4];
-#pragma unroll
-    for (int j = 0; j < 4; ++j) { gp[j] = (MODE & 1) ? ((const f32x4*)gpost)[lane + 64 * j] : (f32x4){0.f, 0.f, 0.f, 0.f}; gn[j] = (MODE & 4) ? ((const f32x4*)gnext)[lane + 64 * j] : (f32x4){0.f, 0.f, 0.f, 0.f}; }
-    for (int m = gw; m < M_; m += NGW) {
-        const float* rrow = (m < MP_) ? resP + (size_t)m * DM : resS + (size_t)(m - MP_) * DM;
-        f32x4 h[4];
-#pragma unroll
-        for (int j = 0; j < 4; ++j) h[j] = ((const f32x4*)rrow)[lane + 64 * j];
+__device__ __forceinline__ void rp_load_res(int m, const float* __restrict__ resP, const float* __restrict__ resS, const bf16_t* hb, int lane, f32x4 (&h)[4]) {
+    if (MODE & 2) { const float* rrow = (m < MP_) ? resP + (size_t)m * DM : resS + (size_t)(m - MP_) * DM;
+#pragma unroll
+        for (int j = 0; j < 4; ++j) h[j] = ((const f32x4*)rrow)[lane + 64 * j]; }
+    else { const u32x2* hr = (const u32x2*)(hb + (size_t)m * DM) + lane;
+#pragma unroll
+        for (int j = 0; j < 4; ++j) { const u32x2 w = hr[64 * j]; h[j] = bf4(w.x, w.y); } }
+}
+template <int MODE>
+__device__ __forceinline__ void rp_finish(int m, f32x4 (&h)[4], f32x4 (&d)[4], const f32x4 (&gp)[4], float sc, bf16_t* hb, float* __restrict__ rsv, float* __restrict__ outf, int lane) {
+    if (MODE & 1) {
+        float ss = 0.f;
+#pragma unroll
+        for (int j = 0; j < 4; ++j) ss += dot4(d[j]);
+        const float rs = sc * rsqrtf(wave_sum(ss) * (1.0f / DM) + EPS_);
+#pragma unroll
+        for (int j = 0; j < 4; ++j) h[j] += d[j] * rs * gp[j];
+    }
+    if (MODE & 4) {
+        float s2 = 0.f;
+#pragma unroll
+        for (int j = 0; j < 4; ++j) s2 += dot4(h[j]);
+        const float rs2 = rsqrtf(wave_sum(s2) * (1.0f / DM) + EPS_);
+        if (lane == 0) rsv[m] = rs2;
+        u32x2* o = (u32x2*)(hb + (size_t)m * DM) + lane;
+#pragma unroll
+        for (int j = 0; j < 4; ++j) { const f32x4 v = h[j]; u32x2 w; w.x = cvt_pk_bf16(v.x, v.y); w.y = cvt_pk_bf16(v.z, v.w); o[64 * j] = w; }
+    }
+    if (MODE & 8) { f32x4* ho = (f32x4*)(outf + (size_t)m * DM) + lane;
+#pragma unroll
+        for (int j = 0; j < 4; ++j) ho[64 * j] = h[j]; }
+}
+template <int MODE, int NSL, int N0>
+__device__ __forceinline__ void rowpass(const bf16_t* __restrict__ dbuf, const float* slab0, const float* slab1, const float* __restrict__ pp, const float* __restrict__ resP, const float* __restrict__ resS,
+                                        bf16_t* hb, float* __restrict__ rsv, float* __restrict__ outf, const float* __restrict__ gpost, float sc, int gw, int NGW, int lane) {
+    f32x4 gp[4];
+#pragma unroll
+    for (int j = 0; j < 4; ++j) gp[j] = (MODE & 1) ? ((const f32x4*)gpost)[lane + 64 * j] : (f32x4){0.f, 0.f, 0.f, 0.f};
+    constexpr int NR = 4;
+    for (int m0 = gw; m0 < MP_; m0 += NR * NGW) {
+        f32x4 hh[NR][4], dd[NR][4]; u32x2 ww[NR][4];
+#pragma unroll
+        for (int q = 0; q < NR; ++q) { const int m = m0 + q * NGW; if (m < MP_) rp_load_res<MODE>(m, resP, resS, hb, lane, hh[q]); }
         if (MODE & 1) {
-            f32x4 d[4]; float ss = 0.f;
-            if (m < MP_) { const u32x2* dr = (const u32x2*)(dbuf + (size_t)m * DM) + lane;
-#pragma unroll
-                for (int j = 0; j < 4; ++j) { const u32x2 w = dr[64 * j]; d[j] = bf4(w.x, w.y); } }
-            else { const f32x4* sr = (const f32x4*)(slab + (size_t)(m - MP_) * DM) + lane;
-#pragma unroll
-                for (int j = 0; j < 4; ++j) d[j] = sr[64 * j];
-                for (int s = 1; s < nsl; ++s) { sr += (1 << 18);
-#pragma unroll
-                    for (int j = 0; j < 4; ++j) d[j] += sr[64 * j]; }
-                if (MODE & 16) { const f32x4* pr = (const f32x4*)(pp + (size_t)m * DM) + lane;
-#pragma unroll
-                    for (int j = 0; j < 4; ++j) { const f32x4 p = pr[64 * j]; d[j].x = pg8::sigmoid_f(d[j].x) * p.x; d[j].y = pg8::sigmoid_f(d[j].y) * p.y; d[j].z = pg8::sigmoid_f(d[j].z) * p.z; d[j].w = pg8::sigmoid_f(d[j].w) * p.w; } } }
-#pragma unroll
-            for (int j = 0; j < 4; ++j) ss += dot4(d[j]);
-            const float rs = sc * rsqrtf(wave_sum(ss) * (1.0f / DM) + EPS_);
-#pragma unroll
-            for (int j = 0; j < 4; ++j) h[j] += d[j] * rs * gp[j];
-        }
-        if (MODE & 2) { f32x4* ho = (f32x4*)(hout + (size_t)m * DM) + lane;
-#pragma unroll
-            for (int j = 0; j < 4; ++j) ho[64 * j] = h[j]; }
-        if (MODE & 4) {
-            float s2 = 0.f;
-#pragma unroll
-            for (int j = 0; j < 4; ++j) s2 += dot4(h[j]);
-            const float rs2 = rsqrtf(wave_sum(s2) * (1.0f / DM) + EPS_);
-            u32x2* o = (u32x2*)(xn + (size_t)m * DM) + lane;
-#pragma unroll
-            for (int j = 0; j < 4; ++j) { const f32x4 v = h[j] * rs2 * gn[j]; u32x2 w; w.x = cvt_pk_bf16(v.x, v.y); w.y = cvt_pk_bf16(v.z, v.w); o[64 * j] = w; }
-        } else if (MODE & 8) {
-            u32x2* o = (u32x2*)(xn + (size_t)m * DM) + lane;
-#pragma unroll
-            for (int j = 0; j < 4; ++j) { const f32x4 v = h[j]; u32x2 w; w.x = cvt_pk_bf16(v.x, v.y); w.y = cvt_pk_bf16(v.z, v.w); o[64 * j] = w; }
-        }
+#pragma unroll
+            for (int q = 0; q < NR; ++q) { const int m = m0 + q * NGW; if (m < MP_) { const u32x2* dr = (const u32x2*)(dbuf + (size_t)m * DM) + lane;
+#pragma unroll
+                for (int j = 0; j < 4; ++j) ww[q][j] = dr[64 * j]; } }
+#pragma unroll
+            for (int q = 0; q < NR; ++q)
+#pragma unroll
+                for (int j = 0; j < 4; ++j) dd[q][j] = bf4(ww[q][j].x, ww[q][j].y);
+        }
+#pragma unroll
+        for (int q = 0; q < NR; ++q) { const int m = m0 + q * NGW; if (m < MP_) rp_finish<MODE>(m, hh[q], dd[q], gp, sc, hb, rsv, outf, lane); }
+    }
+    if (((gw & 1) == 0)) for (int r = (gw >> 3) * 4 + ((gw & 7) >> 1); r < M_ - MP_; r += (NGW >> 3) * 4) {
+        const int m = MP_ + r;
+        f32x4 h[4], d[4];
+        rp_load_res<MODE>(m, resP, resS, hb, lane, h);
+        if (MODE & 1) {
+#pragma unroll
+            for (int j = 0; j < 4; ++j) { f32x4 t[NSL > 0 ? NSL : 1];
+#pragma unroll
+                for (int s = 0; s < NSL; ++s) t[s] = ((const f32x4*)(((s < N0) ? slab0 + ((size_t)s << 20) : slab1 + ((size_t)(s - N0) << 20)) + (size_t)r * DM))[lane + 64 * j];
+                f32x4 acc = {0.f, 0.f, 0.f, 0.f};
+#pragma unroll
+                for (int s = 0; s < NSL; ++s) acc += t[s];
+                d[j] = acc; }
+            if (MODE & 16) { const f32x4* pr = (const f32x4*)(pp + (size_t)m * DM) + lane;
+#pragma unroll
+                for (int j = 0; j < 4; ++j) { const f32x4 p = pr[64 * j]; d[j].x = pg8::sigmoid_f(d[j].x) * p.x; d[j].y = pg8::sigmoid_f(d[j].y) * p.y; d[j].z = pg8::sigmoid_f(d[j].z) * p.z; d[j].w = pg8::sigmoid_f(d[j].w) * p.w; } }
+        }
+        rp_finish<MODE>(m, h, d, gp, sc, hb, rsv, outf, lane);
     }
 }
 
 __device__ __forceinline__ void mixer_phase(const Args& a, LAS unsigned char* lds, const bf16_t* __restrict__ PROJ, bf16_t* __restrict__ YC, int wave, int lane) {
-    constexpr int VP = 272;
-    LAS float* part = (LAS float*)(lds + 512 * VP);
+    constexpr int VP = 1056;
+    LAS float* part = (LAS float*)(lds + 128 * VP);
     const int fr = lane & 15, fq = lane >> 4;
     const float* __restrict__ wsm = a.in[15]; const float* __restrict__ bsm = a.in[16];
     float* out = a.out;
@@ -435,55 +469,69 @@
         int s0 = 0, t0 = 0;
         if (!samp) { s0 = (u & 31) * 64; t0 = s0 & 127; }
         const int CB = R0 - t0, kext = t0 + 64;
-        {
-            const f32x4 vg0 = *(const f32x4*)(a.in[14] + lane * 8), vg1 = *(const f32x4*)(a.in[14] + lane * 8 + 4);
-            for (int s = wave; s < kext; s += 8) {
-                const int row = CB + s;
-                const u32x4 raw = *(const u32x4*)(PROJ + (size_t)row * NIN + 2048 + lane * 8);
-                f32x4 v0 = bf4(raw.x, raw.y), v1 = bf4(raw.z, raw.w);
-                float ss = dot4(v0) + dot4(v1);
-                ss += __shfl_xor(ss, 1); ss += __shfl_xor(ss, 2); ss += __shfl_xor(ss, 4);
-                const float rs = rsqrtf(ss * (1.0f / 64.0f) + EPS_);
-                v0 = v0 * rs * vg0; v1 = v1 * rs * vg1;
-                LAS bf16_t* dst = (LAS bf16_t*)(lds + (lane * 8) * VP + s * 2);
-                const unsigned p0 = cvt_pk_bf16(v0.x, v0.y), p1 = cvt_pk_bf16(v0.z, v0.w), p2 = cvt_pk_bf16(v1.x, v1.y), p3 = cvt_pk_bf16(v1.z, v1.w);
-                dst[0 * (VP / 2)] = (bf16_t)(p0 & 0xffffu); dst[1 * (VP / 2)] = (bf16_t)(p0 >> 16);
-                dst[2 * (VP / 2)] = (bf16_t)(p1 & 0xffffu); dst[3 * (VP / 2)] = (bf16_t)(p1 >> 16);
-                dst[4 * (VP / 2)] = (bf16_t)(p2 & 0xffffu); dst[5 * (VP / 2)] = (bf16_t)(p2 >> 16);
-                dst[6 * (VP / 2)] = (bf16_t)(p3 & 0xffffu); dst[7 * (VP / 2)] = (bf16_t)(p3 >> 16);
-                if (s >= t0) {
-                    if (samp) { float* o = out + OUT_CVS + (size_t)(row - MP_) * 512 + lane * 8; *(f32x4*)o = v0; *(f32x4*)(o + 4) = v1; }
-                    else if (s0 - t0 == 1920) { float* o = out + OUT_CVP + (size_t)((u >> 5) * 128 + s) * 512 + lane * 8; *(f32x4*)o = v0; *(f32x4*)(o + 4) = v1; }
+        const int h = wave; const int nkb = kext >> 5;
+        bf16x8 afr[4][4];
+#pragma unroll
+        for (int kb = 0; kb < 4; ++kb) {
+#pragma unroll
+            for (int tb = 0; tb < 4; ++tb) {
+                f32x4 w0 = {0.f, 0.f, 0.f, 0.f}, w1 = w0; int lim = -1;
+                if (kb < nkb) {
+                    if (!samp) { const int tt = t0 + tb * 16 + fr, sb = kb * 32 + fq * 8; const float* wp = wsm + (size_t)(h * 128 + tt) * 128 + sb;
+                        w0 = *(const f32x4*)wp; w1 = *(const f32x4*)(wp + 4); lim = tt - sb; }
+                    else { const int tt = fr & 7; const float* wp = wsm + (size_t)(h * 128 + tt) * 128;
+                        w0 = *(const f32x4*)wp; w1 = *(const f32x4*)(wp + 4); lim = ((kb * 4 + fq) == (tb * 2 + (fr >> 3))) ? tt : -1; }
                 }
-            }
-        }
-        __syncthreads();
-        const int h = wave;
-        f32x4 acc[4][4];
-#pragma unroll
-        for (int i = 0; i < 4; ++i)
-#pragma unroll
-            for (int j = 0; j < 4; ++j) acc[i][j] = (f32x4){0.f, 0.f, 0.f, 0.f};
-        const int nkb = kext >> 5;
-        for (int kb = 0; kb < nkb; ++kb) {
-            bf16x8 af[4];
-#pragma unroll
-            for (int tb = 0; tb < 4; ++tb) {
-                f32x4 w0, w1; int lim;
-                if (!samp) { const int tt = t0 + tb * 16 + fr, sb = kb * 32 + fq * 8; const float* wp = wsm + (size_t)(h * 128 + tt) * 128 + sb;
-                    w0 = *(const f32x4*)wp; w1 = *(const f32x4*)(wp + 4); lim = tt - sb; }
-                else { const int tt = fr & 7; const float* wp = wsm + (size_t)(h * 128 + tt) * 128;
-                    w0 = *(const f32x4*)wp; w1 = *(const f32x4*)(wp + 4); lim = ((kb * 4 + fq) == (tb * 2 + (fr >> 3))) ? tt : -1; }
                 w0.x = (0 <= lim) ? w0.x : 0.f; w0.y = (1 <= lim) ? w0.y : 0.f; w0.z = (2 <= lim) ? w0.z : 0.f; w0.w = (3 <= lim) ? w0.w : 0.f;
                 w1.x = (4 <= lim) ? w1.x : 0.f; w1.y = (5 <= lim) ? w1.y : 0.f; w1.z = (6 <= lim) ? w1.z : 0.f; w1.w = (7 <= lim) ? w1.w : 0.f;
                 u32x4 pk; pk.x = cvt_pk_bf16(w0.x, w0.y); pk.y = cvt_pk_bf16(w0.z, w0.w); pk.z = cvt_pk_bf16(w1.x, w1.y); pk.w = cvt_pk_bf16(w1.z, w1.w);
-                af[tb] = __builtin_bit_cast(bf16x8, pk);
+                afr[kb][tb] = __builtin_bit_cast(bf16x8, pk);
             }
+        }
+        {
+            const f32x4 vg0 = *(const f32x4*)(a.in[14] + lane * 8), vg1 = *(const f32x4*)(a.in[14] + lane * 8 + 4);
+            for (int sb8 = 0; sb8 < kext; sb8 += 64) {
+                u32x4 raw8[8];
+#pragma unroll
+                for (int i = 0; i < 8; ++i) raw8[i] = *(const u32x4*)(PROJ + (size_t)(CB + sb8 + i * 8 + wave) * NIN + 2048 + lane * 8);
+#pragma unroll
+                for (int i = 0; i < 8; ++i) {
+                    const int s = sb8 + i * 8 + wave, row = CB + s; const u32x4 raw = raw8[i];
+                    f32x4 v0 = bf4(raw.x, raw.y), v1 = bf4(raw.z, raw.w);
+                    float ss = dot4(v0) + dot4(v1);
+                    ss += __shfl_xor(ss, 1); ss += __shfl_xor(ss, 2); ss += __shfl_xor(ss, 4);
+                    const float rs = rsqrtf(ss * (1.0f / 64.0f) + EPS_);
+                    v0 = v0 * rs * vg0; v1 = v1 * rs * vg1;
+                    u32x4 pk; pk.x = cvt_pk_bf16(v0.x, v0.y); pk.y = cvt_pk_bf16(v0.z, v0.w); pk.z = cvt_pk_bf16(v1.x, v1.y); pk.w = cvt_pk_bf16(v1.z, v1.w);
+                    *(LAS u32x4*)(lds + s * VP + lane * 16) = pk;
+                    if (s >= t0) {
+                        if (samp) { float* o = out + OUT_CVS + (size_t)(row - MP_) * 512 + lane * 8; *(f32x4*)o = v0; *(f32x4*)(o + 4) = v1; }
+                        else if (s0 - t0 == 1920) { float* o = out + OUT_CVP + (size_t)((u >> 5) * 128 + s) * 512 + lane * 8; *(f32x4*)o = v0; *(f32x4*)(o + 4) = v1; }
+                    }
+                }
+            }
+        }
+        __syncthreads();
+        f32x4 acc[4][4];
+#pragma unroll
+        for (int i = 0; i < 4; ++i)
+#pragma unroll
+            for (int j = 0; j < 4; ++j) acc[i][j] = (f32x4){0.f, 0.f, 0.f, 0.f};
+#pragma unroll
+        for (int kb = 0; kb < 4; ++kb) if (kb < nkb) {
+            u32x2 r0[4], r1[4];
+            { const unsigned ta = (unsigned)(uintptr_t)(lds + (kb * 32 + fq * 8 + (fr >> 2)) * VP + (h * 64 + (fr & 3) * 4) * 2);
+              asm volatile("ds_read_b64_tr_b16 %0, %8\n\tds_read_b64_tr_b16 %1, %8 offset:4224\n\t"
+                           "ds_read_b64_tr_b16 %2, %8 offset:32\n\tds_read_b64_tr_b16 %3, %8 offset:4256\n\t"
+                           "ds_read_b64_tr_b16 %4, %8 offset:64\n\tds_read_b64_tr_b16 %5, %8 offset:4288\n\t"
+                           "ds_read_b64_tr_b16 %6, %8 offset:96\n\tds_read_b64_tr_b16 %7, %8 offset:4320\n\ts_waitcnt lgkmcnt(0)"
+                           : "=&v"(r0[0]), "=&v"(r1[0]), "=&v"(r0[1]), "=&v"(r1[1]), "=&v"(r0[2]), "=&v"(r1[2]), "=&v"(r0[3]), "=&v"(r1[3]) : "v"(ta) : "memory"); }
 #pragma unroll
             for (int db = 0; db < 4; ++db) {
-                const bf16x8 bfv = *(const LAS bf16x8*)(lds + (h * 64 + db * 16 + fr) * VP + (kb * 32 + fq * 8) * 2);
-#pragma unroll
-                for (int tb = 0; tb < 4; ++tb) acc[tb][db] = __builtin_amdgcn_mfma_f32_16x16x32_bf16(bfv, af[tb], acc[tb][db], 0, 0, 0);
+                u32x4 bq; bq.x = r0[db].x; bq.y = r0[db].y; bq.z = r1[db].x; bq.w = r1[db].y;
+                const bf16x8 bfv = __builtin_bit_cast(bf16x8, bq);
+#pragma unroll
+                for (int tb = 0; tb < 4; ++tb) acc[tb][db] = __builtin_amdgcn_mfma_f32_16x16x32_bf16(bfv, afr[kb][tb], acc[tb][db], 0, 0, 0);
             }
         }
 #pragma unroll
@@ -523,10 +571,12 @@
                 zp2a = bf4(c2.x, c2.y) * bf4(h2.x, h2.y); zp2b = bf4(c2.z, c2.w) * bf4(h2.z, h2.w); zp1a = bf4(c1.x, c1.y) * bf4(h1.x, h1.y); zp1b = bf4(c1.z, c1.w) * bf4(h1.z, h1.w);
             }
             f32x4 ya[8], yb[8]; float ss[8];
+            u32x4 braw8[8], craw8[8], hraw8[8];
+#pragma unroll
+            for (int i = 0; i < 8; ++i) { const bf16_t* pr = PROJ + (size_t)(rb + i) * NIN + c0; braw8[i] = *(const u32x4*)pr; craw8[i] = *(const u32x4*)(pr + 512); hraw8[i] = *(const u32x4*)(pr + 1024); }
 #pragma unroll
             for (int i = 0; i < 8; ++i) {
-                const bf16_t* pr = PROJ + (size_t)(rb + i) * NIN + c0;
-                const u32x4 braw = *(const u32x4*)pr, craw = *(const u32x4*)(pr + 512), hraw = *(const u32x4*)(pr + 1024);
+                const u32x4 braw = braw8[i], craw = craw8[i], hraw = hraw8[i];
                 const f32x4 za = bf4(craw.x, craw.y) * bf4(hraw.x, hraw.y), zb = bf4(craw.z, craw.w) * bf4(hraw.z, hraw.w);
                 const f32x4 ca = w0a * zp2a + w1a * zp1a + w2a * za, cb = w0b * zp2b + w1b * zp1b + w2b * zb;
                 ya[i] = bf4(braw.x, braw.y) * ca; yb[i] = bf4(braw.z, braw.w) * cb;
@@ -562,9 +612,8 @@
     unsigned char* ws = a.ws;
     bf16_t* WGU1 = (bf16_t*)(ws + WS_WGU1); bf16_t* WD1 = (bf16_t*)(ws + WS_WD1); bf16_t* WIN = (bf16_t*)(ws + WS_WIN); bf16_t* WOUT = (bf16_t*)(ws + WS_WOUT);
     bf16_t* WGU2 = (bf16_t*)(ws + WS_WGU2); bf16_t* WD2 = (bf16_t*)(ws + WS_WD2); bf16_t* WPG = (bf16_t*)(ws + WS_WPG); bf16_t* WPP = (bf16_t*)(ws + WS_WPP);
-    bf16_t* XN = (bf16_t*)(ws + WS_XN); bf16_t* ACT = (bf16_t*)(ws + WS_ACT); bf16_t* PROJ = (bf16_t*)(ws + WS_PROJ); bf16_t* PB = (bf16_t*)(ws + WS_PB);
-    bf16_t* DB = (bf16_t*)(ws + WS_D); float* SLAB = (float*)(ws + WS_SLAB); float* PP = (float*)(ws + WS_PP);
-    float* H = a.out;
+    bf16_t* YC = (bf16_t*)(ws + WS_YC); bf16_t* HB = (bf16_t*)(ws + WS_HB); float* RS = (float*)(ws + WS_RS); bf16_t* ACT = (bf16_t*)(ws + WS_ACT); bf16_t* PROJ = (bf16_t*)(ws + WS_PROJ); bf16_t* PB = (bf16_t*)(ws + WS_PB);
+    bf16_t* DB = (bf16_t*)(ws + WS_D); float* SLAB2 = (float*)(ws + WS_SLAB2); float* SLAB4 = (float*)(ws + WS_SLAB4); float* PP = (float*)(ws + WS_PP);
 #define IN(k) (a.ph_lo <= (k) && (k) < a.ph_hi)
 #define REP(k) for (int rep_ = 0; rep_ < (((MK_DUP >> (k)) & 1u) ? 2 : 1); ++rep_)
     XcdBarrier bar; bar.bar = (unsigned*)(ws + WS_BAR); bar.x = 0; bar.st = nullptr;
@@ -582,49 +631,54 @@
         constexpr int I_G = (DM / 64) * (FF / 32), I_D = (FF / 64) * (DM / 32), I_IN = (DM / 64) * (NIN / 32), I_O = (DM / 64) * (DM / 32), I_PP = (PLE / 64) * (DM / 32);
         constexpr int NITEMS = 4 * I_G + 2 * I_D + I_IN + 2 * I_O + I_PP;
         for (int it = gw; it < NITEMS; it += NGW) {
-            int r = it; const float* W; int K, N; bf16_t* WT; int mode = 0;
-            if (r < I_G) { W = a.in[7]; K = DM; N = FF; WT = WGU1; mode = 1; }
-            else if ((r -= I_G) < I_G) { W = a.in[8]; K = DM; N = FF; WT = WGU1; mode = 2; }
-            else if ((r -= I_G) < I_G) { W = a.in[22]; K = DM; N = FF; WT = WGU2; mode = 1; }
-            else if ((r -= I_G) < I_G) { W = a.in[23]; K = DM; N = FF; WT = WGU2; mode = 2; }
+            int r = it; const float* W; int K, N; bf16_t* WT; int mode = 0; const float* gk = nullptr;
+            if (r < I_G) { W = a.in[7]; K = DM; N = FF; WT = WGU1; mode = 1; gk = a.in[5]; }
+            else if ((r -= I_G) < I_G) { W = a.in[8]; K = DM; N = FF; WT = WGU1; mode = 2; gk = a.in[5]; }
+            else if ((r -= I_G) < I_G) { W = a.in[22]; K = DM; N = FF; WT = WGU2; mode = 1; gk = a.in[20]; }
+            else if ((r -= I_G) < I_G) { W = a.in[23]; K = DM; N = FF; WT = WGU2; mode = 2; gk = a.in[20]; }
             else if ((r -= I_G) < I_D) { W = a.in[9]; K = FF; N = DM; WT = WD1; }
             else if ((r -= I_D) < I_D) { W = a.in[24]; K = FF; N = DM; WT = WD2; }
-            else if ((r -= I_D) < I_IN) { W = a.in[12]; K = DM; N = NIN; WT = WIN; }
+            else if ((r -= I_D) < I_IN) { W = a.in[12]; K = DM; N = NIN; WT = WIN; gk = a.in[10]; }
             else if ((r -= I_IN) < I_O) { W = a.in[19]; K = DM; N = DM; WT = WOUT; }
             else if ((r -= I_O) < I_O) { W = a.in[25]; K = DM; N = DM; WT = WPG; }
             else { r -= I_O; W = a.in[26]; K = PLE; N = DM; WT = WPP; }
             const int nblk = N / 32, kb = r / nblk, nb = r % nblk, k0 = 64 * kb, n0 = 32 * nb;
             int drow0 = n0; if (mode) drow0 = (n0 >> 7) * 256 + (n0 & 127) + (mode == 2 ? 128 : 0);
-            transpose_item(W, K, N, WT, k0, n0, drow0, scr, lane);
-        }
-        rowpass<4>(nullptr, nullptr, 0, nullptr, a.in[0], a.in[1], nullptr, XN, nullptr, 0.f, a.in[5], gw, NGW, lane);
+            transpose_item(W, K, N, WT, k0, n0, drow0, scr, lane, gk);
+        }
+        rowpass<2 | 4, 0, 0>(nullptr, nullptr, nullptr, nullptr, a.in[0], a.in[1], HB, RS, nullptr, nullptr, 0.f, gw, NGW, lane);
     }
     SEAM(0);
     const int bid = (int)blockIdx.x;
 #define GEMM_FULL(EPI, Aop, Bop, KK, MM, NN, ...) do { pg8::Gemm g_{Aop, Bop, KK, KK}; pg8::StaticOrder S_; S_.init(MM, NN, G, bid); pg8::EPI E_{__VA_ARGS__}; \
         pg8::gemm_phase<pg8::EPI, pg8::StaticOrder, true, true>(lds, g_, S_, E_); } while (0)
-#define GEMM_SPLIT(Aop, Bop, KK, NSL, ROT) do { pg8::Gemm g_{Aop, Bop, KK, 256}; pg8::SubOrder S_{64, 4, 4, NSL, G, (bid + (ROT)) % G}; pg8::EpiF32Slab E_{SLAB, 64}; \
+#define GEMM_SPLIT(Aop, Bop, KK, NSL, S0, S1, N0) do { pg8::Gemm g_{Aop, Bop, KK, 256}; pg8::SubOrder S_{64, 4, 4, NSL, G, bid}; pg8::EpiF32Slab E_{S0, S1, N0, 64}; \
         pg8::gemm_phase<pg8::EpiF32Slab, pg8::SubOrder, true, true>(lds, g_, S_, E_); } while (0)
-    if (IN(1)) REP(1) GEMM_FULL(EpiSwiglu, XN, WGU1, DM, M_, NGU, ACT, FF);
+    float* const YCF = (float*)YC;
+    if (IN(1)) REP(1) GEMM_FULL(EpiSwiglu, HB, WGU1, DM, M_, NGU, ACT, FF, RS);
     SEAM(1);
-    if (IN(2)) REP(2) { GEMM_FULL(EpiBf16, ACT, WD1, FF, MP_, DM, DB, DM); GEMM_SPLIT(ACT, WD1, FF, 11, 0); }
+    if (IN(2)) REP(2) { GEMM_FULL(EpiBf16, ACT, WD1, FF, MP_, DM, DB, DM, nullptr); GEMM_SPLIT(ACT, WD1, FF, 11, YCF, SLAB2, 8); }
     SEAM(2);
-    if (IN(3)) REP(3) rowpass<1 | 2 | 4>(DB, SLAB, 11, nullptr, a.in[0], a.in[1], H, XN, a.in[6], 0.5f, a.in[10], GW_, NGW, LANE_);
+    if (IN(3)) REP(3) rowpass<1 | 2 | 4, 11, 8>(DB, YCF, SLAB2, nullptr, a.in[0], a.in[1], HB, RS, nullptr, a.in[6], 0.5f, GW_, NGW, LANE_);
     SEAM(3);
-    if (IN(4)) REP(4) GEMM_FULL(EpiBf16, XN, WIN, DM, M_, NIN, PROJ, NIN);
+    if (IN(4)) REP(4) GEMM_FULL(EpiBf16, HB, WIN, DM, M_, NIN, PROJ, NIN, RS);
     SEAM(4);
-    if (IN(5)) REP(5) mixer_phase(a, lds, PROJ, XN, WAVE_, LANE_);
+    if (IN(5)) REP(5) mixer_phase(a, lds, PROJ, YC, WAVE_, LANE_);
     SEAM(5);
-    if (IN(6)) REP(6) { GEMM_FULL(EpiBf16, XN, WOUT, DM, MP_, DM, DB, DM); GEMM_SPLIT(XN, WOUT, DM, 4, 0); }
+#ifdef MK_XBAR
+#pragma nounroll
+    for (int xb_ = 0; xb_ < MK_XBAR; ++xb_) xcd_barrier(bar);
+#endif
+    if (IN(6)) REP(6) { GEMM_FULL(EpiBf16, YC, WOUT, DM, MP_, DM, DB, DM, nullptr); GEMM_SPLIT(YC, WOUT, DM, 4, SLAB4, SLAB4, 4); }
     SEAM(6);
-    if (IN(7)) rowpass<1 | 2 | 4>(DB, SLAB, 4, nullptr, H, H + (size_t)MP_ * DM, H, XN, a.in[11], 1.0f, a.in[20], GW_, NGW, LANE_);
+    if (IN(7)) rowpass<1 | 4, 4, 4>(DB, SLAB4, SLAB4, nullptr, nullptr, nullptr, HB, RS, nullptr, a.in[11], 1.0f, GW_, NGW, LANE_);
     SEAM(7);
-    if (IN(8)) REP(8) GEMM_FULL(EpiSwiglu, XN, WGU2, DM, M_, NGU, ACT, FF);
+    if (IN(8)) REP(8) GEMM_FULL(EpiSwiglu, HB, WGU2, DM, M_, NGU, ACT, FF, RS);
     SEAM(8);
-    if (IN(9)) REP(9) { GEMM_FULL(EpiBf16, ACT, WD2, FF, MP_, DM, DB, DM); GEMM_SPLIT(ACT, WD2, FF, 11, 0); }
+    if (IN(9)) REP(9) { GEMM_FULL(EpiBf16, ACT, WD2, FF, MP_, DM, DB, DM, nullptr); GEMM_SPLIT(ACT, WD2, FF, 11, YCF, SLAB2, 8); }
     SEAM(9);
     if (IN(10)) {
-        rowpass<1 | 2 | 8>(DB, SLAB, 11, nullptr, H, H + (size_t)MP_ * DM, H, XN, a.in[21], 0.5f, nullptr, GW_, NGW, LANE_);
+        rowpass<1 | 4, 11, 8>(DB, YCF, SLAB2, nullptr, nullptr, nullptr, HB, RS, nullptr, a.in[21], 0.5f, GW_, NGW, LANE_);
         const int lane = LANE_, gw = GW_;
         for (int m = gw; m < M_; m += NGW) { const float* pr = (m < MP_) ? a.in[2] + (size_t)m * PLE : a.in[3] + (size_t)(m - MP_) * PLE;
             const f32x4 v = ((const f32x4*)pr)[lane]; u32x2 w; w.x = cvt_pk_bf16(v.x, v.y); w.y = cvt_pk_bf16(v.z, v.w); ((u32x2*)(PB + (size_t)m * PLE))[lane] = w; }
@@ -633,9 +687,9 @@
     if (IN(11)) REP(11) { GEMM_FULL(EpiF32, PB, WPP, PLE, MP_, DM, PP, DM);
         { pg8::Gemm g_{PB, WPP, PLE, PLE}; pg8::SubOrder S_{64, 4, 4, 1, G, (bid >= 64 && bid < 80) ? bid - 64 : -1}; pg8::EpiF32 E_{PP, DM};
           pg8::gemm_phase<pg8::EpiF32, pg8::SubOrder, true, true>(lds, g_, S_, E_); } }
-    if (IN(12)) REP(12) { GEMM_FULL(EpiPle, XN, WPG, DM, MP_, DM, DB, PP, DM); GEMM_SPLIT(XN, WPG, DM, 4, 0); }
+    if (IN(12)) REP(12) { GEMM_FULL(EpiPle, HB, WPG, DM, MP_, DM, DB, PP, DM); GEMM_SPLIT(HB, WPG, DM, 4, SLAB4, SLAB4, 4); }
     SEAM(12);
-    if (IN(13)) rowpass<1 | 2 | 16>(DB, SLAB, 4, PP, H, H + (size_t)MP_ * DM, H, nullptr, a.in[27], 1.0f, nullptr, GW_, NGW, LANE_);
+    if (IN(13)) rowpass<1 | 8 | 16, 4, 4>(DB, SLAB4, SLAB4, PP, nullptr, nullptr, HB, nullptr, a.out, a.in[27], 1.0f, GW_, NGW, LANE_);
 #undef IN
 #undef SEAM
 }
@@ -646,8 +700,7 @@
         if (n_in != 28 || out_size != 19013632 || ws_size < WS_TOTAL) { fprintf(stderr, "kernel_launch: unexpected shapes: n_in %d out %d ws %zu (need %zu)\n", n_in, out_size, ws_size, (size_t)WS_TOTAL); grid = -1; return; }
         int dev = 0, cus = 0, per_cu = 0;
         if (hipGetDevice(&dev) != hipSuccess || hipDeviceGetAttribute(&cus, hipDeviceAttributeMultiprocessorCount, dev) != hipSuccess) { fprintf(stderr, "kernel_launch: device query failed\n"); grid = -1; return; }
-        if (hipFuncSetAttribute((const void*)fwd_kernel<true>, hipFuncAttributeMaxDynamicSharedMemorySize, LDS_BYTES) != hipSuccess ||
-            hipFuncSetAttribute((const void*)fwd_kernel<false>, hipFuncAttributeMaxDynamicSharedMemorySize, LDS_BYTES) != hipSuccess) { fprintf(stderr, "kernel_launch: hipFuncSetAttribute failed\n"); grid = -1; return; }
+        if (hipFuncSetAttribute((const void*)fwd_kernel<true>, hipFuncAttributeMaxDynamicSharedMemorySize, LDS_BYTES) != hipSuccess) { fprintf(stderr, "kernel_launch: hipFuncSetAttribute failed\n"); grid = -1; return; }
         if (hipOccupancyMaxActiveBlocksPerMultiprocessor(&per_cu, (const void*)fwd_kernel<true>, 512, LDS_BYTES) != hipSuccess || per_cu < 1) { fprintf(stderr, "kernel_launch: occupancy query says %d blocks per CU\n", per_cu); per_cu = 1; }
         (void)hipGetLastError();
         grid = cus * per_cu;
@@ -663,7 +716,5 @@
     void* args[] = {&a};
     const hipError_t e = hipLaunchCooperativeKernel((const void*)fwd_kernel<true>, dim3(grid), dim3(512), args, LDS_BYTES, stream);
     if (e != hipSuccess) fprintf(stderr, "kernel_launch: cooperative launch failed: %s (grid %d)\n", hipGetErrorString(e), grid);
-#else
-    for (int p = 0; p < NPHASE; ++p) { a.ph_lo = p; a.ph_hi = p + 1; hipLaunchKernelGGL(fwd_kernel<false>, dim3(grid), dim3(512), LDS_BYTES, stream, a); }
 #endif
 }
```

New measurement: 986.5 us. 6.9% less time.
